# Kernel optimization log

Measured on AMD Instinct MI355X. Metric: run time of the kernel, lower is better.

## Reference

```python
"""Hybrid bidirectional encoder block with parallel head groups (Hymba-style).

One layer:
  h  = RMSNorm(x)
  z  = h @ W_in                       -> [q | k | v | u] column partition
  ya = 2-D neighbourhood attention(q, k, v)   (16 heads x 64, QK-norm, 2-D rel-pos bias)
  ys = bidirectional S5 (u)           (64 channel groups x 16, 64-dim complex state per group) + GELU + GLU
  x  = x + concat(RMSNorm(ya), RMSNorm(ys)) @ W_out
  x  = x + SwiGLU(RMSNorm(x))

Inputs: x [BATCH, SEQ, D_MODEL] float32 plus per-layer parameters stacked on a leading DEPTH axis.
Output: [BATCH, SEQ, D_MODEL].
"""
import math
import jax, jax.numpy as jnp
from jax import lax

D_MODEL = 2048
BATCH = 4
SEQ = 4096
DEPTH = 1

GRID_W = 64
WIN_H = 8
WIN_W = 16
ATTN_WIDTH = D_MODEL // 2
SSM_WIDTH = D_MODEL - ATTN_WIDTH
MIX_WIDTH = ATTN_WIDTH + SSM_WIDTH
HEAD_DIM = 64
N_HEADS = ATTN_WIDTH // HEAD_DIM
SSM_GROUP_CH = 16
SSM_GROUPS = SSM_WIDTH // SSM_GROUP_CH
SSM_STATE = 64
N_DIRS = 2
D_FF = ((8 * D_MODEL + 3 * 256 - 1) // (3 * 256)) * 256
IN_WIDTH = 3 * ATTN_WIDTH + SSM_WIDTH
RMS_EPS = 1e-6
NEG_INF = -1e30


def rmsnorm(x, g):
    xf = x.astype(jnp.float32)
    y = xf * lax.rsqrt(jnp.mean(xf * xf, axis=-1, keepdims=True) + RMS_EPS)
    return (y * g.astype(jnp.float32)).astype(x.dtype)


def neighbourhood_attention(q, k, v, q_gain, k_gain, rpb):
    """q,k,v: [B, S, H, Dh]; rpb: [H, 2*WIN_H-1, 2*WIN_W-1]. Returns [B, S, H*Dh]."""
    b, s, h, dh = q.shape
    rows = s // GRID_W
    kh = min(WIN_H, rows)
    q = rmsnorm(q, q_gain)
    k = rmsnorm(k, k_gain)
    qg = q.reshape(b, rows, GRID_W, h, dh)
    kg = k.reshape(b, rows, GRID_W, h, dh)
    vg = v.reshape(b, rows, GRID_W, h, dh)
    r_idx = jnp.arange(rows)
    row_start = jnp.clip(r_idx - kh // 2, 0, rows - kh)
    key_rows = row_start[:, None] + jnp.arange(kh)[None, :]
    k_blk = kg[:, key_rows]
    v_blk = vg[:, key_rows]
    c_idx = jnp.arange(GRID_W)
    col_start = jnp.clip(c_idx - WIN_W // 2, 0, GRID_W - WIN_W)
    col_in = (c_idx[None, :] >= col_start[:, None]) & (c_idx[None, :] < col_start[:, None] + WIN_W)
    dr_idx = key_rows - r_idx[:, None] + (WIN_H - 1)
    dc_idx = jnp.clip(c_idx[None, :] - c_idx[:, None], -(WIN_W - 1), WIN_W - 1) + (WIN_W - 1)
    bias = rpb[:, dr_idx[:, None, :, None], dc_idx[None, :, None, :]].astype(jnp.float32)
    scale = 1.0 / math.sqrt(dh)
    scores = jnp.einsum('brqhd,brikhd->bhrqik', qg, k_blk).astype(jnp.float32) * scale
    scores = jnp.where(col_in[None, None, None, :, None, :], scores + bias[None], NEG_INF)
    p = jax.nn.softmax(scores.reshape(b, h, rows, GRID_W, kh * GRID_W), axis=-1)
    p = p.reshape(b, h, rows, GRID_W, kh, GRID_W).astype(v.dtype)
    out = jnp.einsum('bhrqik,brikhd->brqhd', p, v_blk)
    return out.reshape(b, s, h * dh)


def _linear_recurrence(e1, e2):
    a1, b1 = e1
    a2, b2 = e2
    return a2 * a1, a2 * b1 + b2


def s5_bidirectional(u, a_re, a_im, b_re, b_im, c_re, c_im, log_step, d_skip, w_glu, b_glu):
    """u: [B, S, SSM_WIDTH]. a_*: [2, G, P]; b_*: [2, G, P, C]; c_*: [2, G, C, P];
    log_step: [2, G]; d_skip: [SSM_WIDTH]; w_glu: [SSM_WIDTH, SSM_WIDTH]; b_glu: [SSM_WIDTH]."""
    b, s, _ = u.shape
    ug = u.astype(jnp.float32).reshape(b, s, SSM_GROUPS, SSM_GROUP_CH)
    uc = lax.complex(ug, jnp.zeros_like(ug))
    y = jnp.zeros_like(ug)
    for d in range(N_DIRS):
        lam = lax.complex(jnp.minimum(a_re[d].astype(jnp.float32), -1e-4), a_im[d].astype(jnp.float32))
        dt = jnp.exp(log_step[d].astype(jnp.float32))[:, None]
        lam_bar = jnp.exp(lam * dt)
        b_mat = lax.complex(b_re[d].astype(jnp.float32), b_im[d].astype(jnp.float32))
        b_bar = ((lam_bar - 1.0) / lam)[:, :, None] * b_mat
        c_mat = lax.complex(c_re[d].astype(jnp.float32), c_im[d].astype(jnp.float32))
        bu = jnp.einsum('bsgc,gpc->bsgp', uc, b_bar)
        a_seq = jnp.broadcast_to(lam_bar[None, None], (1, s, SSM_GROUPS, SSM_STATE))
        _, states = lax.associative_scan(_linear_recurrence, (a_seq, bu), reverse=(d == 1), axis=1)
        y = y + jnp.real(jnp.einsum('bsgp,gcp->bsgc', states, c_mat))
    y = y.reshape(b, s, SSM_WIDTH) + d_skip.astype(jnp.float32) * ug.reshape(b, s, SSM_WIDTH)
    y = jax.nn.gelu(y.astype(u.dtype))
    return y * jax.nn.sigmoid(y @ w_glu + b_glu)


def setup_inputs(seed: int = 0) -> dict:
    key = jax.random.key(seed)
    ks = jax.random.split(key, 24)
    f32 = jnp.float32
    L, G, P, C = DEPTH, SSM_GROUPS, SSM_STATE, SSM_GROUP_CH
    nrm = lambda k, shp, sc: jax.random.normal(k, shp, f32) * sc
    a_im_base = jnp.pi * jnp.arange(P, dtype=f32)
    return {
        "x": jax.random.normal(ks[0], (BATCH, SEQ, D_MODEL), f32),
        "g_mix": 1.0 + nrm(ks[1], (L, D_MODEL), 0.05),
        "w_in": nrm(ks[2], (L, D_MODEL, IN_WIDTH), D_MODEL ** -0.5),
        "q_gain": 1.0 + nrm(ks[3], (L, HEAD_DIM), 0.05),
        "k_gain": 1.0 + nrm(ks[4], (L, HEAD_DIM), 0.05),
        "rpb": nrm(ks[5], (L, N_HEADS, 2 * WIN_H - 1, 2 * WIN_W - 1), 0.5),
        "ssm_a_re": -0.5 + nrm(ks[6], (L, N_DIRS, G, P), 0.01),
        "ssm_a_im": a_im_base + nrm(ks[7], (L, N_DIRS, G, P), 0.01),
        "ssm_b_re": nrm(ks[8], (L, N_DIRS, G, P, C), (2 * C) ** -0.5),
        "ssm_b_im": nrm(ks[9], (L, N_DIRS, G, P, C), (2 * C) ** -0.5),
        "ssm_c_re": nrm(ks[10], (L, N_DIRS, G, C, P), (2 * P) ** -0.5),
        "ssm_c_im": nrm(ks[11], (L, N_DIRS, G, C, P), (2 * P) ** -0.5),
        "ssm_log_step": jax.random.uniform(ks[12], (L, N_DIRS, G), f32, math.log(1e-3), math.log(1e-1)),
        "ssm_d": nrm(ks[13], (L, SSM_WIDTH), 1.0),
        "w_glu": nrm(ks[14], (L, SSM_WIDTH, SSM_WIDTH), SSM_WIDTH ** -0.5),
        "b_glu": nrm(ks[15], (L, SSM_WIDTH), 0.02),
        "g_out_attn": 1.0 + nrm(ks[16], (L, ATTN_WIDTH), 0.05),
        "g_out_ssm": 1.0 + nrm(ks[17], (L, SSM_WIDTH), 0.05),
        "w_out": nrm(ks[18], (L, MIX_WIDTH, D_MODEL), MIX_WIDTH ** -0.5),
        "g_ffn": 1.0 + nrm(ks[19], (L, D_MODEL), 0.05),
        "w_ffn_gate": nrm(ks[20], (L, D_MODEL, D_FF), D_MODEL ** -0.5),
        "w_ffn_up": nrm(ks[21], (L, D_MODEL, D_FF), D_MODEL ** -0.5),
        "w_ffn_down": nrm(ks[22], (L, D_FF, D_MODEL), D_FF ** -0.5),
    }


def reference(x, g_mix, w_in, q_gain, k_gain, rpb, ssm_a_re, ssm_a_im, ssm_b_re, ssm_b_im,
              ssm_c_re, ssm_c_im, ssm_log_step, ssm_d, w_glu, b_glu, g_out_attn, g_out_ssm,
              w_out, g_ffn, w_ffn_gate, w_ffn_up, w_ffn_down):
    b, s, _ = x.shape
    for l in range(DEPTH):
        h = rmsnorm(x, g_mix[l])
        z = h @ w_in[l]
        q, k, v, u = jnp.split(z, [ATTN_WIDTH, 2 * ATTN_WIDTH, 3 * ATTN_WIDTH], axis=-1)
        q = q.reshape(b, s, N_HEADS, HEAD_DIM)
        k = k.reshape(b, s, N_HEADS, HEAD_DIM)
        v = v.reshape(b, s, N_HEADS, HEAD_DIM)
        ya = neighbourhood_attention(q, k, v, q_gain[l], k_gain[l], rpb[l])
        ys = s5_bidirectional(u, ssm_a_re[l], ssm_a_im[l], ssm_b_re[l], ssm_b_im[l],
                              ssm_c_re[l], ssm_c_im[l], ssm_log_step[l], ssm_d[l],
                              w_glu[l], b_glu[l])
        y = jnp.concatenate([rmsnorm(ya, g_out_attn[l]), rmsnorm(ys, g_out_ssm[l])], axis=-1)
        x = x + y @ w_out[l]
        h = rmsnorm(x, g_ffn[l])
        x = x + (jax.nn.silu(h @ w_ffn_gate[l]) * (h @ w_ffn_up[l])) @ w_ffn_down[l]
    return x
```

## Files before the change

### kernel.hip

```cpp
#include <hip/hip_runtime.h>
#include <cstdio>
#include <cstdint>

#define DUP_PHASE (-1)
#ifndef MK_N_LAUNCHES
#define MK_N_LAUNCHES 1
#endif

#define GAS __attribute__((address_space(1)))
#define LAS __attribute__((address_space(3)))
typedef unsigned short bf16_t;
typedef short bf16x8 __attribute__((ext_vector_type(8)));
typedef short s16x4 __attribute__((ext_vector_type(4)));
typedef float f32x4 __attribute__((ext_vector_type(4)));
typedef float f32x2 __attribute__((ext_vector_type(2)));
typedef unsigned u32x4 __attribute__((ext_vector_type(4)));
typedef unsigned u32x2 __attribute__((ext_vector_type(2)));

constexpr int BATCH = 4, SEQ = 4096, DM = 2048, M = BATCH * SEQ;
constexpr int AW = 1024, SW = 1024, NH = 16, HD = 64, NQKV = 3 * AW, INW = 4096, DFF = 5632;
constexpr int GRIDW = 64, NROWS = SEQ / GRIDW;
constexpr int SG = 64, SC = 16, SP = 64;
constexpr int CL = 32, NCH = SEQ / CL, RCH = M / CL;
constexpr int KS5 = CL * SC + 256;
constexpr float RMS_EPS = 1e-6f;
constexpr int NPHASE = 7;

constexpr size_t MiB = 1u << 20;
constexpr size_t WS_CTL = 0, CTL_ZERO_BYTES = 65536;
constexpr size_t WS_WIN = 1 * MiB, WS_WGLU = 17 * MiB, WS_WOUT = 19 * MiB, WS_WGU = 27 * MiB, WS_WD = 71 * MiB;
constexpr size_t WS_WST = 93 * MiB, WS_TW = 109 * MiB, WS_LAML = 157 * MiB;
constexpr size_t WS_XN = 158 * MiB;
constexpr size_t WS_BIG = 222 * MiB;
constexpr size_t WS_A5 = WS_BIG + 96 * MiB, WS_E = WS_BIG + 144 * MiB;
constexpr size_t WS_YAYS = 398 * MiB, WS_SSQ = 462 * MiB, WS_YG = 464 * MiB, WS_END = 496 * MiB;
constexpr size_t WS_SSQA16 = WS_SSQ, WS_SSQA = WS_SSQ + 1 * MiB, WS_SSQS4 = WS_SSQA + 65536, WS_SSQX8 = WS_SSQS4 + 4 * 65536, WS_SSQ0 = WS_SSQX8 + 8 * 65536;
static_assert(WS_SSQ0 + 65536 <= WS_END, "ssq");
constexpr int CW_BAR = 4096;
static_assert((size_t)(CW_BAR + 3456) * 4 <= CTL_ZERO_BYTES, "ctl");

constexpr int RING_BYTES = 131072;
constexpr int MISC_OFF = 143360;
constexpr int LDS_BYTES = 147456;

__device__ __forceinline__ unsigned cvt_pk_bf16(float lo, float hi) { unsigned r; asm volatile("v_cvt_pk_bf16_f32 %0, %1, %2" : "=v"(r) : "v"(lo), "v"(hi)); return r; }
__device__ __forceinline__ float bf_lo(unsigned w) { return __uint_as_float(w << 16); }
__device__ __forceinline__ float bf_hi(unsigned w) { return __uint_as_float(w & 0xffff0000u); }
__device__ __forceinline__ float fast_rcp(float x) { return __builtin_amdgcn_rcpf(x); }
__device__ __forceinline__ float fast_exp2(float x) { return __builtin_amdgcn_exp2f(x); }
__device__ __forceinline__ float sigmoidf_(float x) { return fast_rcp(1.0f + fast_exp2(-1.44269504089f * x)); }
__device__ __forceinline__ float gelu_tanh(float x) { const float t = x * (1.0f + 0.044715f * x * x); return x * fast_rcp(1.0f + fast_exp2(-2.30220818f * t)); }
__device__ __forceinline__ float wave_sum(float v) {
#pragma unroll
    for (int o = 1; o < 64; o <<= 1) v += __shfl_xor(v, o);
    return v;
}

namespace pg8 {
constexpr int BM = 256, BK = 64, HALF = 128, HTB = HALF * BK * 2, NXCD = 8, WGM = 8;
__host__ __device__ __forceinline__ int lds_byte(int r, int c) { const int st = (r >> 4) * 2 + (c >> 5), rr = r & 15, cc = c & 31, ob = rr * 64 + cc * 2; return st * 1024 + (ob ^ (((ob >> 9) & 1) << 5)); }
__host__ __device__ __forceinline__ void stage_rc(int b, int& R, int& C) { const int st = b / 1024, sb = b % 1024, swz = sb ^ (((sb >> 9) & 1) << 5); R = (st >> 1) * 16 + swz / 64; C = (st & 1) * 32 + (swz % 64) / 2; }
__host__ __device__ __forceinline__ int perm32(int rho) { const int n = rho >> 4, i = rho & 15; return 8 * (i >> 2) + 4 * n + (i & 3); }

struct Unit { int pm, pn, g, kh; };
struct Gemm { const bf16_t* A; const bf16_t* Bt; int lda, ldb, K; size_t sA, sB; };

struct StaticOrder {
    int nM, nN, nwg, G, c;
    __device__ void init(int M_, int N_, int G_, int c_) { nM = M_ / BM; nN = N_ / BM; nwg = nM * nN; G = G_; c = c_; }
    __device__ bool next(int i, Unit& u) const {
        const long L = (long)i * G + c; if (L >= nwg) return false;
        int wgid = (int)L; { const int q = nwg / NXCD, r = nwg % NXCD, xcd = wgid % NXCD, off = wgid / NXCD; wgid = (xcd < r ? xcd * (q + 1) : r * (q + 1) + (xcd - r) * q) + off; }
        const int nig = WGM * nN, gid = wgid / nig, fm = gid * WGM, gsz = (nM - fm) < WGM ? (nM - fm) : WGM;
        u.pm = fm + ((wgid % nig) % gsz); u.pn = (wgid % nig) / gsz; u.g = 0; u.kh = 0; return true;
    }
};
struct SplitKOrder {
    StaticOrder so;
    __device__ bool next(int i, Unit& u) const { if (!so.next(i >> 1, u)) return false; u.kh = i & 1; return true; }
};
struct ListOrder {
    int n; Unit u0, u1;
    __device__ bool next(int i, Unit& u) const { if (i >= n) return false; u = i == 0 ? u0 : u1; return true; }
};
struct BatchOrder {
    int nM, nN, nwg, G, c;
    __device__ void init(int nM_, int nN_, int nb, int G_, int c_) { nM = nM_; nN = nN_; nwg = nM * nN * nb; G = G_; c = c_; }
    __device__ bool next(int i, Unit& u) const {
        const long L = (long)i * G + c; if (L >= nwg) return false;
        const int l = (int)L; u.pn = l % nN; u.pm = (l / nN) % nM; u.g = (l / (nN * nM)) % SG; u.kh = 0; return true;
    }
};

template <class Epi, class Sched>
__device__ __forceinline__ void gemm_phase(LAS unsigned char* lds, const Gemm g, const Sched& S, const Epi& E) {
    int tid = threadIdx.x; asm volatile("" : "+v"(tid));
    const int wid = __builtin_amdgcn_readfirstlane(tid >> 6), lane = tid & 63, wr = wid >> 2, wc = wid & 3, fr = lane & 15, fq = lane >> 4;
    const int K = g.K, nt = K / BK;
    unsigned voffA[2], voffB[2];
#pragma unroll
    for (int i = 0; i < 2; ++i) { int R, C; stage_rc(tid * 16 + i * 8192, R, C); const int Rb = Epi::PERM ? ((R & ~31) + perm32(R & 31)) : R;
        voffA[i] = (unsigned)(R * g.lda + C) * 2u; voffB[i] = (unsigned)(Rb * g.ldb + C) * 2u; }
    const size_t kstep = (size_t)(BK * 2);
    const size_t hstepA = (size_t)HALF * g.lda * 2, hstepB = (size_t)HALF * g.ldb * 2;
    const unsigned ldsw = (unsigned)wid * 1024u;
    const int aoff = lds_byte(wr * 64 + fr, fq * 8), boff = lds_byte(wc * 32 + fr, fq * 8);
#define PG8_SA(b, h) (((b) * 2 + (h)) * HTB)
#define PG8_SB(b, h) ((4 + (b) * 2 + (h)) * HTB)
#define PG8_STAGE(bufoff, gbase, voff) do { _Pragma("unroll") for (int _i = 0; _i < 2; ++_i) \
        __builtin_amdgcn_global_load_lds((const unsigned*)((const char*)(gbase) + (voff)[_i]), (LAS unsigned*)(lds + (bufoff) + ldsw + _i * 8192), 16, 0, 0); } while (0)
#define PG8_LDA(dst, b, h) do { _Pragma("unroll") for (int m = 0; m < 4; ++m) _Pragma("unroll") for (int k = 0; k < 2; ++k) dst[m][k] = *(const LAS bf16x8*)(lds + PG8_SA(b, h) + aoff + m * 2048 + k * 1024); } while (0)
#define PG8_LDB(dst, b, h) do { _Pragma("unroll") for (int n = 0; n < 2; ++n) _Pragma("unroll") for (int k = 0; k < 2; ++k) dst[n][k] = *(const LAS bf16x8*)(lds + PG8_SB(b, h) + boff + n * 2048 + k * 1024); } while (0)
#define PG8_MMA(ai, bj, At, Bt) do { __builtin_amdgcn_s_setprio(1); _Pragma("unroll") for (int m = 0; m < 4; ++m) _Pragma("unroll") for (int n = 0; n < 2; ++n) _Pragma("unroll") for (int k = 0; k < 2; ++k) \
        acc[ai][bj][m][n] = __builtin_amdgcn_mfma_f32_16x16x32_bf16(Bt[n][k], At[m][k], acc[ai][bj][m][n], 0, 0, 0); __builtin_amdgcn_s_setprio(0); } while (0)
#define PG8_WAIT_V(n) asm volatile("s_waitcnt vmcnt(" #n ")" ::: "memory")
#define PG8_WAIT_L(n) asm volatile("s_waitcnt lgkmcnt(" #n ")" ::: "memory")
#define PG8_BAR __builtin_amdgcn_s_barrier()
#define PG8_SCHED __builtin_amdgcn_sched_barrier(0)
    Unit cur, nxt; int ui = 0;
    if (!S.next(0, cur)) return;
    f32x4 acc[2][2][4][2];
#pragma unroll
    for (int a = 0; a < 2; ++a)
#pragma unroll
        for (int b = 0; b < 2; ++b)
#pragma unroll
            for (int m = 0; m < 4; ++m)
#pragma unroll
                for (int n = 0; n < 2; ++n) acc[a][b][m][n] = (f32x4){0.f, 0.f, 0.f, 0.f};
    bf16x8 At[4][2], B0[2][2], B1[2][2];
    const char* cA = (const char*)g.A + ((size_t)cur.g * g.sA + (size_t)cur.pm * BM * g.lda + (size_t)cur.kh * K) * 2;
    const char* cB = (const char*)g.Bt + ((size_t)cur.g * g.sB + (size_t)cur.pn * BM * g.ldb + (size_t)cur.kh * K) * 2;
    PG8_STAGE(PG8_SB(0, 0), cB, voffB); PG8_STAGE(PG8_SB(0, 1), cB + hstepB, voffB); PG8_STAGE(PG8_SA(0, 0), cA, voffA); PG8_STAGE(PG8_SA(0, 1), cA + hstepA, voffA);
    if (wr == 1) PG8_BAR;
    PG8_WAIT_V(2); PG8_BAR;
    PG8_STAGE(PG8_SB(1, 0), cB + kstep, voffB); PG8_STAGE(PG8_SA(1, 0), cA + kstep, voffA); PG8_STAGE(PG8_SB(1, 1), cB + hstepB + kstep, voffB);
    PG8_WAIT_V(6); PG8_BAR;
    for (;;) {
        const bool has_next = S.next(ui + 1, nxt);
        const char* nA = has_next ? (const char*)g.A + ((size_t)nxt.g * g.sA + (size_t)nxt.pm * BM * g.lda + (size_t)nxt.kh * K) * 2 : cA;
        const char* nB = has_next ? (const char*)g.Bt + ((size_t)nxt.g * g.sB + (size_t)nxt.pn * BM * g.ldb + (size_t)nxt.kh * K) * 2 : cB;
        for (int t = 0; t < nt; t += 2) {
            const bool last = (t == nt - 2);
            const char* a1 = cA + (size_t)(t + 1) * kstep;
            const char* a2 = last ? nA : cA + (size_t)(t + 2) * kstep; const char* b2 = last ? nB : cB + (size_t)(t + 2) * kstep;
            const char* a3 = a2 + kstep; const char* b3 = b2 + kstep;
            PG8_LDB(B0, 0, 0); PG8_LDB(B1, 0, 1); PG8_SCHED; PG8_LDA(At, 0, 0); PG8_STAGE(PG8_SA(1, 1), a1 + hstepA, voffA);
            PG8_WAIT_V(8); PG8_WAIT_L(0); PG8_BAR; PG8_MMA(0, 0, At, B0); PG8_MMA(0, 1, At, B1); PG8_BAR; PG8_SCHED;
            PG8_LDA(At, 0, 1); PG8_STAGE(PG8_SB(0, 0), b2, voffB); PG8_STAGE(PG8_SB(0, 1), b2 + hstepB, voffB); PG8_STAGE(PG8_SA(0, 0), a2, voffA);
            PG8_WAIT_V(8); PG8_WAIT_L(0); PG8_BAR; PG8_MMA(1, 0, At, B0); PG8_MMA(1, 1, At, B1); PG8_BAR; PG8_SCHED;
            PG8_LDB(B0, 1, 0); PG8_LDB(B1, 1, 1); PG8_SCHED; PG8_LDA(At, 1, 0); PG8_STAGE(PG8_SA(0, 1), a2 + hstepA, voffA);
            PG8_WAIT_V(8); PG8_WAIT_L(0); PG8_BAR; PG8_MMA(0, 0, At, B0); PG8_MMA(0, 1, At, B1); PG8_BAR; PG8_SCHED;
            PG8_LDA(At, 1, 1); PG8_STAGE(PG8_SB(1, 0), b3, voffB); PG8_STAGE(PG8_SB(1, 1), b3 + hstepB, voffB); PG8_STAGE(PG8_SA(1, 0), a3, voffA);
            PG8_WAIT_V(8); PG8_WAIT_L(0); PG8_BAR; PG8_MMA(1, 0, At, B0); PG8_MMA(1, 1, At, B1); PG8_BAR; PG8_SCHED;
        }
        if (wr == 0) PG8_BAR;
        E(acc, cur, wr, wc, fr, fq);
        if (!has_next) break;
        if (!(Epi::KSPLIT && cur.kh == 0)) {
#pragma unroll
        for (int a = 0; a < 2; ++a)
#pragma unroll
            for (int b = 0; b < 2; ++b)
#pragma unroll
                for (int m = 0; m < 4; ++m)
#pragma unroll
                    for (int n = 0; n < 2; ++n) acc[a][b][m][n] = (f32x4){0.f, 0.f, 0.f, 0.f};
        }
        cur = nxt; cA = nA; cB = nB; ++ui;
        if (wr == 1) PG8_BAR;
    }
    PG8_WAIT_V(0);
    PG8_BAR;
#undef PG8_SA
#undef PG8_SB
#undef PG8_STAGE
#undef PG8_LDA
#undef PG8_LDB
#undef PG8_MMA
#undef PG8_WAIT_V
#undef PG8_WAIT_L
#undef PG8_BAR
#undef PG8_SCHED
}

__device__ __forceinline__ u32x4 pack8(const f32x4 a, const f32x4 b) { u32x4 w; w.x = cvt_pk_bf16(a[0], a[1]); w.y = cvt_pk_bf16(a[2], a[3]); w.z = cvt_pk_bf16(b[0], b[1]); w.w = cvt_pk_bf16(b[2], b[3]); return w; }

struct EpiZ {
    static constexpr bool PERM = true, KSPLIT = false;
    bf16_t* QKV; bf16_t* A5; const float* qg; const float* kg; LAS float* X; const float* ssq0;
    __device__ __forceinline__ void operator()(f32x4 (&acc)[2][2][4][2], const Unit& u, int wr, int wc, int fr, int fq) const {
        float rs0[2][4];
#pragma unroll
        for (int ai = 0; ai < 2; ++ai)
#pragma unroll
            for (int m = 0; m < 4; ++m) rs0[ai][m] = __builtin_amdgcn_rsqf(ssq0[u.pm * BM + ai * HALF + wr * 64 + m * 16 + fr] * (1.0f / DM) + RMS_EPS);
        if (u.pn < 8) {
#pragma unroll
            for (int ai = 0; ai < 2; ++ai)
#pragma unroll
                for (int m = 0; m < 4; ++m)
#pragma unroll
                    for (int bj = 0; bj < 2; ++bj) { const f32x4 a0 = acc[ai][bj][m][0], a1 = acc[ai][bj][m][1];
                        float ss = (a0[0] * a0[0] + a0[1] * a0[1]) + (a0[2] * a0[2] + a0[3] * a0[3]) + (a1[0] * a1[0] + a1[1] * a1[1]) + (a1[2] * a1[2] + a1[3] * a1[3]);
                        ss += __shfl_xor(ss, 16); ss += __shfl_xor(ss, 32);
                        if (fq == 0) X[(ai * HALF + wr * 64 + m * 16 + fr) * 8 + bj * 4 + wc] = ss; }
            asm volatile("s_waitcnt lgkmcnt(0)" ::: "memory"); __builtin_amdgcn_s_barrier(); asm volatile("" ::: "memory");
            const float* gp = (u.pn < 4 ? qg : kg) + ((wc & 1) * 32 + 8 * fq); const float gs = u.pn < 4 ? 0.125f * 1.44269504089f : 1.0f;
            const f32x4 g0 = *(const f32x4*)gp * gs, g1 = *(const f32x4*)(gp + 4) * gs;
#pragma unroll
            for (int ai = 0; ai < 2; ++ai)
#pragma unroll
                for (int m = 0; m < 4; ++m) { const int rl = ai * HALF + wr * 64 + m * 16 + fr, row = u.pm * BM + rl;
#pragma unroll
                    for (int bj = 0; bj < 2; ++bj) { const f32x2 pr = *(const LAS f32x2*)(X + rl * 8 + bj * 4 + (wc & 2)); const float r0 = rs0[ai][m], rn = r0 * __builtin_amdgcn_rsqf((pr.x + pr.y) * (r0 * r0) * (1.0f / HD) + RMS_EPS);
                        const int c8 = u.pn * BM + bj * HALF + wc * 32 + 8 * fq;
                        *(u32x4*)(QKV + (size_t)row * NQKV + c8) = pack8(acc[ai][bj][m][0] * g0 * rn, acc[ai][bj][m][1] * g1 * rn); } }
            return;
        }
#pragma unroll
        for (int ai = 0; ai < 2; ++ai)
#pragma unroll
            for (int m = 0; m < 4; ++m) { const int row = u.pm * BM + ai * HALF + wr * 64 + m * 16 + fr;
#pragma unroll
                for (int bj = 0; bj < 2; ++bj) { const int c8 = u.pn * BM + bj * HALF + wc * 32 + 8 * fq; const u32x4 w = pack8(acc[ai][bj][m][0] * rs0[ai][m], acc[ai][bj][m][1] * rs0[ai][m]);
                    if (u.pn < 12) *(u32x4*)(QKV + (size_t)row * NQKV + c8) = w;
                    else { const int ch = c8 - NQKV, gg = ch >> 4, c0 = ch & 15, R = row >> 5, s = row & 31; *(u32x4*)(A5 + ((size_t)gg * RCH + R) * KS5 + s * SC + c0) = w; } } }
    }
};
struct EpiE {
    static constexpr bool PERM = false, KSPLIT = false;
    float* E;
    __device__ __forceinline__ void operator()(f32x4 (&acc)[2][2][4][2], const Unit& u, int wr, int wc, int fr, int fq) const {
#pragma unroll
        for (int ai = 0; ai < 2; ++ai)
#pragma unroll
            for (int m = 0; m < 4; ++m) { const int R = u.pm * BM + ai * HALF + wr * 64 + m * 16 + fr; float* rowp = E + ((size_t)u.g * RCH + R) * 256 + wc * 32 + 4 * fq;
#pragma unroll
                for (int bj = 0; bj < 2; ++bj)
#pragma unroll
                    for (int n = 0; n < 2; ++n) *(f32x4*)(rowp + bj * HALF + n * 16) = acc[ai][bj][m][n]; }
    }
};
struct EpiS5Out {
    static constexpr bool PERM = true, KSPLIT = false;
    bf16_t* Yg;
    __device__ __forceinline__ void operator()(f32x4 (&acc)[2][2][4][2], const Unit& u, int wr, int wc, int fr, int fq) const {
#pragma unroll
        for (int ai = 0; ai < 2; ++ai)
#pragma unroll
            for (int m = 0; m < 4; ++m) { const int R = u.pm * BM + ai * HALF + wr * 64 + m * 16 + fr;
#pragma unroll
                for (int bj = 0; bj < 2; ++bj) { const int n8 = u.pn * BM + bj * HALF + wc * 32 + 8 * fq, s = n8 >> 4, c0 = n8 & 15;
                    f32x4 v0 = acc[ai][bj][m][0], v1 = acc[ai][bj][m][1];
#pragma unroll
                    for (int e = 0; e < 4; ++e) { v0[e] = gelu_tanh(v0[e]); v1[e] = gelu_tanh(v1[e]); }
                    *(u32x4*)(Yg + (size_t)(R * CL + s) * SW + u.g * SC + c0) = pack8(v0, v1); } }
    }
};
struct EpiGlu {
    static constexpr bool PERM = true, KSPLIT = false;
    const bf16_t* Yg; const float* bias; bf16_t* YAYS; float* ssq4; LAS float* X;
    __device__ __forceinline__ void operator()(f32x4 (&acc)[2][2][4][2], const Unit& u, int wr, int wc, int fr, int fq) const {
        const int c8b = u.pn * BM + wc * 32 + 8 * fq;
        f32x4 bv[2][2];
#pragma unroll
        for (int bj = 0; bj < 2; ++bj)
#pragma unroll
            for (int n = 0; n < 2; ++n) bv[bj][n] = *(const f32x4*)(bias + c8b + bj * HALF + 4 * n);
#pragma unroll
        for (int ai = 0; ai < 2; ++ai) {
            u32x4 yv[4][2];
#pragma unroll
            for (int m = 0; m < 4; ++m)
#pragma unroll
                for (int bj = 0; bj < 2; ++bj) yv[m][bj] = *(const u32x4*)(Yg + (size_t)(u.pm * BM + ai * HALF + wr * 64 + m * 16 + fr) * SW + c8b + bj * HALF);
#pragma unroll
            for (int m = 0; m < 4; ++m) { const int row = u.pm * BM + ai * HALF + wr * 64 + m * 16 + fr; float ss = 0.f;
#pragma unroll
                for (int bj = 0; bj < 2; ++bj) { const int c8 = c8b + bj * HALF; const u32x4 y = yv[m][bj];
                    const f32x4 a0 = acc[ai][bj][m][0] + bv[bj][0], a1 = acc[ai][bj][m][1] + bv[bj][1];
                    f32x4 v0, v1;
                    v0[0] = bf_lo(y.x) * sigmoidf_(a0[0]); v0[1] = bf_hi(y.x) * sigmoidf_(a0[1]); v0[2] = bf_lo(y.y) * sigmoidf_(a0[2]); v0[3] = bf_hi(y.y) * sigmoidf_(a0[3]);
                    v1[0] = bf_lo(y.z) * sigmoidf_(a1[0]); v1[1] = bf_hi(y.z) * sigmoidf_(a1[1]); v1[2] = bf_lo(y.w) * sigmoidf_(a1[2]); v1[3] = bf_hi(y.w) * sigmoidf_(a1[3]);
#pragma unroll
                    for (int e = 0; e < 4; ++e) ss += v0[e] * v0[e] + v1[e] * v1[e];
                    *(u32x4*)(YAYS + (size_t)row * DM + AW + c8) = pack8(v0, v1); }
                ss += __shfl_xor(ss, 16); ss += __shfl_xor(ss, 32);
                if (fq == 0) X[(ai * HALF + wr * 64 + m * 16 + fr) * 4 + wc] = ss; }
            asm volatile("" ::: "memory"); }
        asm volatile("s_waitcnt lgkmcnt(0)" ::: "memory"); __builtin_amdgcn_s_barrier(); asm volatile("" ::: "memory");
        if (wc == 0 && fq == 0) {
#pragma unroll
            for (int ai = 0; ai < 2; ++ai)
#pragma unroll
                for (int m = 0; m < 4; ++m) { const int rl = ai * HALF + wr * 64 + m * 16 + fr; const f32x4 p = *(const LAS f32x4*)(X + rl * 4);
                    ssq4[(size_t)u.pn * M + u.pm * BM + rl] = (p[0] + p[1]) + (p[2] + p[3]); } }
    }
};
struct EpiRes1 {
    static constexpr bool PERM = true, KSPLIT = true;
    const bf16_t* xb; bf16_t* XB; const float* ssqa; const float* ssqs4; float* ssqx8; LAS float* X;
    __device__ __forceinline__ void operator()(f32x4 (&acc)[2][2][4][2], const Unit& u, int wr, int wc, int fr, int fq) const {
        if (u.kh == 0) {
#pragma unroll
        for (int ai = 0; ai < 2; ++ai)
#pragma unroll
            for (int m = 0; m < 4; ++m) { const int row = u.pm * BM + ai * HALF + wr * 64 + m * 16 + fr;
                const float sq = (ssqs4[row] + ssqs4[M + row]) + (ssqs4[2 * M + row] + ssqs4[3 * M + row]);
                const float ra = __builtin_amdgcn_rsqf(ssqa[row] * (1.0f / AW) + RMS_EPS), rs = __builtin_amdgcn_rsqf(sq * (1.0f / SW) + RMS_EPS), f = ra * fast_rcp(rs);
#pragma unroll
                for (int bj = 0; bj < 2; ++bj)
#pragma unroll
                    for (int n = 0; n < 2; ++n) acc[ai][bj][m][n] *= f; }
        return; }
        float rsv[2][4];
#pragma unroll
        for (int ai = 0; ai < 2; ++ai)
#pragma unroll
            for (int m = 0; m < 4; ++m) { const int row = u.pm * BM + ai * HALF + wr * 64 + m * 16 + fr;
                const float sq = (ssqs4[row] + ssqs4[M + row]) + (ssqs4[2 * M + row] + ssqs4[3 * M + row]); rsv[ai][m] = __builtin_amdgcn_rsqf(sq * (1.0f / SW) + RMS_EPS); }
#pragma unroll
        for (int am = 0; am < 4; ++am) { const int ai = am >> 1, mb = (am & 1) * 2;
            u32x4 xv[2][2];
#pragma unroll
            for (int mm = 0; mm < 2; ++mm)
#pragma unroll
                for (int bj = 0; bj < 2; ++bj) xv[mm][bj] = *(const u32x4*)(xb + (size_t)(u.pm * BM + ai * HALF + wr * 64 + (mb + mm) * 16 + fr) * DM + u.pn * BM + bj * HALF + wc * 32 + 8 * fq);
#pragma unroll
            for (int mm = 0; mm < 2; ++mm) { const int m = mb + mm; const int row = u.pm * BM + ai * HALF + wr * 64 + m * 16 + fr; float ss = 0.f; const float rs = rsv[ai][m];
#pragma unroll
                for (int bj = 0; bj < 2; ++bj) { const size_t off = (size_t)row * DM + u.pn * BM + bj * HALF + wc * 32 + 8 * fq;
                    const u32x4 x4 = xv[mm][bj]; f32x4 x0, x1; x0[0] = bf_lo(x4.x); x0[1] = bf_hi(x4.x); x0[2] = bf_lo(x4.y); x0[3] = bf_hi(x4.y); x1[0] = bf_lo(x4.z); x1[1] = bf_hi(x4.z); x1[2] = bf_lo(x4.w); x1[3] = bf_hi(x4.w);
                    const f32x4 v0 = x0 + acc[ai][bj][m][0] * rs, v1 = x1 + acc[ai][bj][m][1] * rs;
#pragma unroll
                    for (int e = 0; e < 4; ++e) ss += v0[e] * v0[e] + v1[e] * v1[e];
                    *(u32x4*)(XB + off) = pack8(v0, v1); }
                ss += __shfl_xor(ss, 16); ss += __shfl_xor(ss, 32);
                if (fq == 0) X[(ai * HALF + wr * 64 + m * 16 + fr) * 4 + wc] = ss; }
            asm volatile("" ::: "memory"); }
        asm volatile("s_waitcnt lgkmcnt(0)" ::: "memory"); __builtin_amdgcn_s_barrier(); asm volatile("" ::: "memory");
        if (wc == 0 && fq == 0) {
#pragma unroll
            for (int ai = 0; ai < 2; ++ai)
#pragma unroll
                for (int m = 0; m < 4; ++m) { const int rl = ai * HALF + wr * 64 + m * 16 + fr; const f32x4 p = *(const LAS f32x4*)(X + rl * 4);
                    ssqx8[(size_t)u.pn * M + u.pm * BM + rl] = (p[0] + p[1]) + (p[2] + p[3]); } }
    }
};
struct EpiSwiGLU {
    static constexpr bool PERM = true, KSPLIT = false;
    bf16_t* H; const float* ssqx8;
    __device__ __forceinline__ void operator()(f32x4 (&acc)[2][2][4][2], const Unit& u, int wr, int wc, int fr, int fq) const {
        float rsv[2][4];
#pragma unroll
        for (int ai = 0; ai < 2; ++ai)
#pragma unroll
            for (int m = 0; m < 4; ++m) { const int row = u.pm * BM + ai * HALF + wr * 64 + m * 16 + fr; float sq = 0.f;
#pragma unroll
                for (int t = 0; t < 8; ++t) sq += ssqx8[(size_t)t * M + row];
                rsv[ai][m] = __builtin_amdgcn_rsqf(sq * (1.0f / DM) + RMS_EPS); }
#pragma unroll
        for (int ai = 0; ai < 2; ++ai)
#pragma unroll
            for (int m = 0; m < 4; ++m) { const int row = u.pm * BM + ai * HALF + wr * 64 + m * 16 + fr; const float rs = rsv[ai][m];
                const float nrs = rs * -1.44269504089f, rs2 = rs * rs; f32x4 hv[2];
#pragma unroll
                for (int n = 0; n < 2; ++n)
#pragma unroll
                    for (int hf = 0; hf < 2; ++hf) { const f32x2 ga = (f32x2){acc[ai][0][m][n][2 * hf], acc[ai][0][m][n][2 * hf + 1]}, ua = (f32x2){acc[ai][1][m][n][2 * hf], acc[ai][1][m][n][2 * hf + 1]};
                        const f32x2 t = ga * nrs; f32x2 ev; ev.x = fast_exp2(t.x); ev.y = fast_exp2(t.y);
                        const f32x2 dv = ev + 1.0f; f32x2 rv; rv.x = fast_rcp(dv.x); rv.y = fast_rcp(dv.y);
                        const f32x2 hh = ((ga * ua) * rs2) * rv; hv[n][2 * hf] = hh.x; hv[n][2 * hf + 1] = hh.y; }
                *(u32x4*)(H + (size_t)row * DFF + u.pn * HALF + wc * 32 + 8 * fq) = pack8(hv[0], hv[1]); }
    }
};
struct EpiRes2 {
    static constexpr bool PERM = true, KSPLIT = false;
    float* out; const bf16_t* XB;
    __device__ __forceinline__ void operator()(f32x4 (&acc)[2][2][4][2], const Unit& u, int wr, int wc, int fr, int fq) const {
#pragma unroll
        for (int ai = 0; ai < 2; ++ai) {
            u32x4 xb[4][2];
#pragma unroll
            for (int m = 0; m < 4; ++m)
#pragma unroll
                for (int bj = 0; bj < 2; ++bj) xb[m][bj] = *(const u32x4*)(XB + (size_t)(u.pm * BM + ai * HALF + wr * 64 + m * 16 + fr) * DM + u.pn * BM + wc * 32 + 8 * fq + bj * HALF);
#pragma unroll
            for (int m = 0; m < 4; ++m) { const size_t roff = (size_t)(u.pm * BM + ai * HALF + wr * 64 + m * 16 + fr) * DM + u.pn * BM + wc * 32 + 8 * fq;
#pragma unroll
                for (int bj = 0; bj < 2; ++bj) { const size_t off = roff + bj * HALF; const u32x4 x4 = xb[m][bj];
                    f32x4 v0, v1; v0[0] = bf_lo(x4.x); v0[1] = bf_hi(x4.x); v0[2] = bf_lo(x4.y); v0[3] = bf_hi(x4.y); v1[0] = bf_lo(x4.z); v1[1] = bf_hi(x4.z); v1[2] = bf_lo(x4.w); v1[3] = bf_hi(x4.w);
                    *(f32x4*)(out + off) = v0 + acc[ai][bj][m][0]; *(f32x4*)(out + off + 4) = v1 + acc[ai][bj][m][1]; } }
            asm volatile("" ::: "memory"); }
    }
};
}

#define RLX_AGENT __ATOMIC_RELAXED, __HIP_MEMORY_SCOPE_AGENT
#define XB_TMO      128
#define XB_XCNT(j)  (256  + 64 * (j))
#define XB_XSUB(j)  (1280 + 64 * (j))
#define XB_XGEN(j)  (2304 + 64 * (j))
#define XB_TOP      3328
#define XB_TOPGEN   3392
#define XCD_BAR_WORDS 3456
#define XB_SPIN_CAP (1u << 24)
__device__ __forceinline__ unsigned xb_ld(unsigned* p)              { return __hip_atomic_load(p, __ATOMIC_RELAXED, __HIP_MEMORY_SCOPE_AGENT); }
__device__ __forceinline__ unsigned xb_add(unsigned* p, unsigned v) { return __hip_atomic_fetch_add(p, v, __ATOMIC_RELAXED, __HIP_MEMORY_SCOPE_AGENT); }
__device__ __forceinline__ unsigned xb_xcc_id() { return (unsigned)__builtin_amdgcn_s_getreg((3 << 11) | 20) & 0xFu; }
#define XB_SPIN(cond, bar) do { unsigned _sp = 0; while (cond) { __builtin_amdgcn_s_sleep(1); \
    if ((++_sp & 255u) == 0u) { if (xb_ld(&(bar)[XB_TMO])) break; if (_sp > XB_SPIN_CAP) { atomicAdd(&(bar)[XB_TMO], 1u); break; } } } } while (0)
struct XcdBarrier { unsigned* bar; unsigned x; volatile LAS unsigned* st; };
__device__ __forceinline__ XcdBarrier xcd_barrier_post(unsigned* bar, volatile LAS unsigned* st) {
    XcdBarrier b; b.bar = bar; b.x = xb_xcc_id(); b.st = st;
    if (threadIdx.x == 0) (void)xb_add(&bar[XB_XCNT(b.x)], 1u);
    return b;
}
__device__ __forceinline__ void xcd_barrier_complete(unsigned* bar, unsigned x, unsigned& nloc, unsigned& nx) {
    const unsigned G = gridDim.x * gridDim.y * gridDim.z;
    unsigned sum, cnt, mine, sp = 0u;
    for (;;) {
        sum = 0u; cnt = 0u; mine = 0u;
#pragma unroll
        for (unsigned j = 0; j < 16; ++j) { const unsigned c = xb_ld(&bar[XB_XCNT(j)]); sum += c; cnt += (c > 0u) ? 1u : 0u; mine = (j == x) ? c : mine; }
        if (sum == G) break;
        __builtin_amdgcn_s_sleep(1);
        if ((++sp & 255u) == 0u) { if (xb_ld(&bar[XB_TMO])) break; if (sp > XB_SPIN_CAP) { atomicAdd(&bar[XB_TMO], 1u); break; } }
    }
    nloc = mine > 0u ? mine : 1u; nx = cnt > 0u ? cnt : 1u;
}
__device__ __forceinline__ void xcd_barrier(const XcdBarrier& b) {
    asm volatile("s_waitcnt vmcnt(0)" ::: "memory");
    __syncthreads();
    if (threadIdx.x == 0) {
        unsigned* bar = b.bar;
        __builtin_amdgcn_s_waitcnt(0);
        unsigned nloc = b.st[0], nx = b.st[1];
        if (nloc == 0u) { xcd_barrier_complete(bar, b.x, nloc, nx); b.st[0] = nloc; b.st[1] = nx; }
        const unsigned old = xb_add(&bar[XB_XSUB(b.x)], 1u);
        const unsigned gen = old / nloc;
        if (old + 1u == (gen + 1u) * nloc) {
            __builtin_amdgcn_fence(__ATOMIC_RELEASE, "agent");
            asm volatile("s_waitcnt vmcnt(0)" ::: "memory");
            const unsigned og = xb_add(&bar[XB_TOP], 1u);
            const unsigned tg = og / nx;
            if (og + 1u == (tg + 1u) * nx) xb_add(&bar[XB_TOPGEN], 1u);
            else XB_SPIN(xb_ld(&bar[XB_TOPGEN]) == tg, bar);
            __builtin_amdgcn_fence(__ATOMIC_ACQUIRE, "agent");
            xb_add(&bar[XB_XGEN(b.x)], 1u);
            asm volatile("s_waitcnt vmcnt(0)" ::: "memory");
        } else {
            XB_SPIN(xb_ld(&bar[XB_XGEN(b.x)]) == gen, bar);
            __builtin_amdgcn_fence(__ATOMIC_ACQUIRE, "agent");
            asm volatile("s_waitcnt vmcnt(0)" ::: "memory");
        }
    }
    __syncthreads();
}

struct Args { const float* in[23]; float* out; unsigned char* ws; int ph_lo, ph_hi, li, dup; };
enum { I_X = 0, I_GMIX, I_WIN, I_QG, I_KG, I_RPB, I_ARE, I_AIM, I_BRE, I_BIM, I_CRE, I_CIM, I_LS, I_D, I_WGLU, I_BGLU, I_GOA, I_GOS, I_WOUT, I_GFFN, I_WG, I_WU, I_WD };

#define LDS_WAIT() asm volatile("s_waitcnt lgkmcnt(0)" ::: "memory")

__device__ __forceinline__ void p0_transpose_item(const float* W, int N, const float* kscale, bf16_t* WT, int ldd, int drow0, int k0, int n0, int lane) {
    const int c = lane >> 3, n4 = (lane & 7) * 4;
    const float* src = W + (size_t)(k0 + 8 * c) * N + n0 + n4;
    f32x4 v[2][8];
#pragma unroll
    for (int h = 0; h < 2; ++h)
#pragma unroll
        for (int i = 0; i < 8; ++i) v[h][i] = __builtin_nontemporal_load((const f32x4*)(src + (size_t)i * N + 32 * h));
    if (kscale) { const f32x4 s0 = *(const f32x4*)(kscale + k0 + 8 * c), s1 = *(const f32x4*)(kscale + k0 + 8 * c + 4);
#pragma unroll
        for (int h = 0; h < 2; ++h)
#pragma unroll
            for (int i = 0; i < 8; ++i) v[h][i] *= (i < 4 ? s0[i & 3] : s1[i & 3]); }
#pragma unroll
    for (int h = 0; h < 2; ++h)
#pragma unroll
        for (int e = 0; e < 4; ++e) { u32x4 o; o.x = cvt_pk_bf16(v[h][0][e], v[h][1][e]); o.y = cvt_pk_bf16(v[h][2][e], v[h][3][e]); o.z = cvt_pk_bf16(v[h][4][e], v[h][5][e]); o.w = cvt_pk_bf16(v[h][6][e], v[h][7][e]);
            *(u32x4*)(WT + (size_t)(drow0 + 32 * h + n4 + e) * ldd + k0 + 8 * c) = o; }
}

__device__ __forceinline__ void dsincos(double a, double& s, double& c) {
    const double k = __builtin_rint(a * 0.63661977236758134308);
    double r = __builtin_fma(-k, 1.57079632679489655800e+00, a);
    r = __builtin_fma(-k, 6.12323399573676603587e-17, r);
    const double r2 = r * r;
    double sp = -7.6471637318198164759e-13; sp = sp * r2 + 1.6059043836821614599e-10; sp = sp * r2 - 2.5052108385441718775e-08; sp = sp * r2 + 2.7557319223985890653e-06;
    sp = sp * r2 - 1.9841269841269841270e-04; sp = sp * r2 + 8.3333333333333333333e-03; sp = sp * r2 - 1.6666666666666666667e-01; sp = sp * r2 * r + r;
    double cp = 4.7794773323873852974e-14; cp = cp * r2 - 1.1470745597729724714e-11; cp = cp * r2 + 2.0876756987868098979e-09; cp = cp * r2 - 2.7557319223985890653e-07;
    cp = cp * r2 + 2.4801587301587301587e-05; cp = cp * r2 - 1.3888888888888888889e-03; cp = cp * r2 + 4.1666666666666666667e-02; cp = cp * r2 - 0.5; cp = cp * r2 + 1.0;
    const int q = (int)((long long)k) & 3;
    s = (q == 0) ? sp : (q == 1) ? cp : (q == 2) ? -sp : -cp;
    c = (q == 0) ? cp : (q == 1) ? -sp : (q == 2) ? -cp : sp;
}

struct S5Params { f32x4 br4, bi4, cr4, ci4; float are, aim, ls; };
__device__ __forceinline__ void p0_s5_params(const Args& a, int g, int tid, S5Params& P) {
    const float* a_re = a.in[I_ARE]; const float* a_im = a.in[I_AIM]; const float* b_re = a.in[I_BRE]; const float* b_im = a.in[I_BIM];
    const float* c_re = a.in[I_CRE]; const float* c_im = a.in[I_CIM]; const float* lstep = a.in[I_LS];
#pragma unroll
    for (int j = 0; j < 4; ++j) { const int i = tid + 512 * j, c = i & 15, p = (i >> 4) & 63, d = i >> 10;
        const size_t bi = (((size_t)d * SG + g) * SP + p) * SC + c, ci = (((size_t)d * SG + g) * SC + c) * SP + p;
        P.br4[j] = b_re[bi]; P.bi4[j] = b_im[bi]; P.cr4[j] = c_re[ci]; P.ci4[j] = c_im[ci]; }
    { const int p = tid & 63, d = (tid >> 6) & 1; P.are = a_re[(d * SG + g) * SP + p]; P.aim = a_im[(d * SG + g) * SP + p]; P.ls = lstep[d * SG + g]; }
}
__device__ __forceinline__ void p0_s5_tables(const Args& a, LAS unsigned char* lds, int g, int q, int tid, const S5Params& P) {
    LAS f32x2* LP = (LAS f32x2*)lds;
    LAS float* Bb = (LAS float*)(lds + 33792);
    LAS f32x2* Cm = (LAS f32x2*)(lds + 50176);
    LAS float* Kt = (LAS float*)(lds + 66560);
    const float* dsk = a.in[I_D];
    unsigned char* ws = a.ws;
    __syncthreads();
    LAS f32x2* Fp = (LAS f32x2*)(Kt);
    if (tid < 128) { const int p = tid & 63, d = tid >> 6;
        const double lre = (double)fminf(P.are, -1e-4f), lim = (double)P.aim, dt = exp((double)P.ls);
        const double mag = exp(lre * dt); double sn, cs; dsincos(lim * dt, sn, cs);
        const double lr = mag * cs, li = mag * sn;
        const double nr = lr - 1.0, ni = li, den = 1.0 / (lre * lre + lim * lim);
        Fp[d * 64 + p] = (f32x2){(float)((nr * lre + ni * lim) * den), (float)((ni * lre - nr * lim) * den)};
        double wr_ = 1.0, wi_ = 0.0;
        for (int tau = 0; tau <= CL; ++tau) { LP[(d * 64 + p) * 33 + tau] = (f32x2){(float)wr_, (float)wi_}; const double t_ = wr_ * lr - wi_ * li; wi_ = wr_ * li + wi_ * lr; wr_ = t_; } }
    __syncthreads();
#pragma unroll
    for (int j = 0; j < 4; ++j) { const int i = tid + 512 * j, c = i & 15, p = (i >> 4) & 63, d = i >> 10; const f32x2 f = Fp[d * 64 + p];
        Bb[(d * 64 + p) * 32 + c] = f.x * P.br4[j] - f.y * P.bi4[j]; Bb[(d * 64 + p) * 32 + 16 + c] = f.x * P.bi4[j] + f.y * P.br4[j];
        Cm[i] = (f32x2){P.cr4[j], P.ci4[j]}; }
    __syncthreads();
    if (q == 0 && tid < 128) { const int p = tid & 63, d = tid >> 6; ((f32x2*)(ws + WS_LAML))[(g * 2 + d) * SP + p] = LP[(d * 64 + p) * 33 + CL]; }
    { const int wv = __builtin_amdgcn_readfirstlane(tid >> 6), l = tid & 63, c16 = l & 15, g4 = l >> 4;
#pragma unroll 1
      for (int d = 0; d < 2; ++d) {
        bf16x8 Bf[4];
#pragma unroll
        for (int ks = 0; ks < 4; ++ks) { float v[8];
#pragma unroll
            for (int j = 0; j < 8; ++j) v[j] = Bb[(d * 64 + 32 * (ks & 1) + 8 * g4 + j) * 32 + (ks >> 1) * 16 + c16];
            u32x4 w; w.x = cvt_pk_bf16(v[0], v[1]); w.y = cvt_pk_bf16(v[2], v[3]); w.z = cvt_pk_bf16(v[4], v[5]); w.w = cvt_pk_bf16(v[6], v[7]); Bf[ks] = __builtin_bit_cast(bf16x8, w); }
#pragma unroll 1
        for (int tt = 0; tt < 4; ++tt) { const int tau = wv + 8 * tt;
            f32x4 acc = (f32x4){0.f, 0.f, 0.f, 0.f};
#pragma unroll
            for (int ks = 0; ks < 2; ++ks) { float gr[8], gi[8];
#pragma unroll
                for (int j = 0; j < 8; ++j) { const int p = 32 * ks + 8 * g4 + j; const f32x2 cm = Cm[(d * 64 + p) * 16 + c16], lp = LP[(d * 64 + p) * 33 + tau];
                    gr[j] = cm.x * lp.x - cm.y * lp.y; gi[j] = -(cm.x * lp.y + cm.y * lp.x); }
                u32x4 wr_, wi_; wr_.x = cvt_pk_bf16(gr[0], gr[1]); wr_.y = cvt_pk_bf16(gr[2], gr[3]); wr_.z = cvt_pk_bf16(gr[4], gr[5]); wr_.w = cvt_pk_bf16(gr[6], gr[7]);
                wi_.x = cvt_pk_bf16(gi[0], gi[1]); wi_.y = cvt_pk_bf16(gi[2], gi[3]); wi_.z = cvt_pk_bf16(gi[4], gi[5]); wi_.w = cvt_pk_bf16(gi[6], gi[7]);
                acc = __builtin_amdgcn_mfma_f32_16x16x32_bf16(__builtin_bit_cast(bf16x8, wr_), Bf[ks], acc, 0, 0, 0);
                acc = __builtin_amdgcn_mfma_f32_16x16x32_bf16(__builtin_bit_cast(bf16x8, wi_), Bf[2 + ks], acc, 0, 0, 0); }
#pragma unroll
            for (int e = 0; e < 4; ++e) Kt[((d * 32 + tau) * 16 + 4 * g4 + e) * 16 + c16] = acc[e]; } } }
    __syncthreads();
    { const int d = q >> 1, ri = q & 1, p = tid >> 3, s0 = (tid & 7) * 4;
      bf16_t* dst = (bf16_t*)(ws + WS_WST) + ((size_t)g * 256 + q * 64 + p) * 512 + s0 * 16;
      float bx_[16], by_[16];
#pragma unroll
      for (int e = 0; e < 16; ++e) { bx_[e] = Bb[(d * 64 + p) * 32 + e]; by_[e] = Bb[(d * 64 + p) * 32 + 16 + e]; }
#pragma unroll
      for (int sp = 0; sp < 4; ++sp) { const int pw = d == 0 ? (CL - 1 - (s0 + sp)) : (s0 + sp); const f32x2 lp = LP[(d * 64 + p) * 33 + pw]; float v[16];
#pragma unroll
          for (int e = 0; e < 16; ++e) v[e] = ri == 0 ? (lp.x * bx_[e] - lp.y * by_[e]) : (lp.x * by_[e] + lp.y * bx_[e]);
          u32x4 w0, w1; w0.x = cvt_pk_bf16(v[0], v[1]); w0.y = cvt_pk_bf16(v[2], v[3]); w0.z = cvt_pk_bf16(v[4], v[5]); w0.w = cvt_pk_bf16(v[6], v[7]);
          w1.x = cvt_pk_bf16(v[8], v[9]); w1.y = cvt_pk_bf16(v[10], v[11]); w1.z = cvt_pk_bf16(v[12], v[13]); w1.w = cvt_pk_bf16(v[14], v[15]);
          *(u32x4*)(dst + sp * 16) = w0; *(u32x4*)(dst + sp * 16 + 8) = w1; } }
    { const int c = tid & 15, s = 8 * q + ((tid >> 4) & 7), hi2 = tid >> 7;
      bf16_t* dst = (bf16_t*)(ws + WS_TW) + ((size_t)g * 512 + s * 16 + c) * KS5;
      const float dsv = dsk[g * SC + c];
#pragma unroll 1
      for (int it = 0; it < 8; ++it) { const int sp = hi2 + 4 * it; f32x4 v[4];
          const LAS f32x4* k0 = (const LAS f32x4*)(Kt + ((sp <= s ? (s - sp) : (32 + sp - s)) * 16 + c) * 16);
#pragma unroll
          for (int e = 0; e < 4; ++e) v[e] = k0[e];
          if (sp == s) { const LAS f32x4* k1 = (const LAS f32x4*)(Kt + (32 * 16 + c) * 16);
#pragma unroll
              for (int e = 0; e < 4; ++e) v[e] += k1[e];
#pragma unroll
              for (int e = 0; e < 4; ++e)
#pragma unroll
                  for (int k = 0; k < 4; ++k) v[e][k] += (c == 4 * e + k) ? dsv : 0.f; }
          u32x4 w0, w1; w0.x = cvt_pk_bf16(v[0][0], v[0][1]); w0.y = cvt_pk_bf16(v[0][2], v[0][3]); w0.z = cvt_pk_bf16(v[1][0], v[1][1]); w0.w = cvt_pk_bf16(v[1][2], v[1][3]);
          w1.x = cvt_pk_bf16(v[2][0], v[2][1]); w1.y = cvt_pk_bf16(v[2][2], v[2][3]); w1.z = cvt_pk_bf16(v[3][0], v[3][1]); w1.w = cvt_pk_bf16(v[3][2], v[3][3]);
          *(u32x4*)(dst + sp * 16) = w0; *(u32x4*)(dst + sp * 16 + 8) = w1; }
      { const int d = hi2 >> 1, ri = hi2 & 1, pw = d == 0 ? (s + 1) : (CL - s);
#pragma unroll 1
        for (int pb = 0; pb < 8; ++pb) { float v[8];
#pragma unroll
            for (int e = 0; e < 8; ++e) { const int p = 8 * pb + e; const f32x2 cm = Cm[(d * 64 + p) * 16 + c], lp = LP[(d * 64 + p) * 33 + pw];
                v[e] = ri == 0 ? (cm.x * lp.x - cm.y * lp.y) : -(cm.x * lp.y + cm.y * lp.x); }
            u32x4 w; w.x = cvt_pk_bf16(v[0], v[1]); w.y = cvt_pk_bf16(v[2], v[3]); w.z = cvt_pk_bf16(v[4], v[5]); w.w = cvt_pk_bf16(v[6], v[7]);
            *(u32x4*)(dst + 512 + hi2 * 64 + 8 * pb) = w; } } }
    __syncthreads();
}

__device__ __forceinline__ void p0_prologue(const Args& a, LAS unsigned char* lds, int vcu, int G, int tid) {
    asm volatile("" : "+v"(tid));
    const int wave = __builtin_amdgcn_readfirstlane(tid >> 6), lane = tid & 63;
    unsigned char* ws = a.ws;
    S5Params P5; p0_s5_params(a, (vcu < SG * 4 ? vcu : SG * 4 - 1) >> 2, tid, P5);
    if (vcu & 1) { for (int it = vcu; it < SG * 4; it += G) { if (it != vcu) p0_s5_params(a, it >> 2, tid, P5); p0_s5_tables(a, lds, it >> 2, it & 3, tid, P5); } }
    const int gw = vcu * 8 + wave, NGW = G * 8;
    constexpr int I_IN = (DM / 64) * (INW / 64), I_GL = (SW / 64) * (SW / 64), I_OUT = (DM / 64) * (DM / 64), I_GU = (DM / 64) * (DFF / 64), I_DN = (DFF / 64) * (DM / 64);
    constexpr int NITEMS = I_IN + I_GL + I_OUT + 2 * I_GU + I_DN;
    for (int it = gw; it < NITEMS; it += NGW) {
        int r = it;
        if (r < I_IN) { const int nb = INW / 64, kb = r / nb, n0 = (r % nb) * 64; p0_transpose_item(a.in[I_WIN], INW, a.in[I_GMIX], (bf16_t*)(ws + WS_WIN), DM, n0, kb * 64, n0, lane); continue; } r -= I_IN;
        if (r < I_GL) { const int nb = SW / 64, kb = r / nb, n0 = (r % nb) * 64; p0_transpose_item(a.in[I_WGLU], SW, nullptr, (bf16_t*)(ws + WS_WGLU), SW, n0, kb * 64, n0, lane); continue; } r -= I_GL;
        if (r < I_OUT) { const int nb = DM / 64, kb = r / nb, n0 = (r % nb) * 64, k0 = kb * 64;
            p0_transpose_item(a.in[I_WOUT], DM, k0 < AW ? a.in[I_GOA] : a.in[I_GOS] - AW, (bf16_t*)(ws + WS_WOUT), DM, n0, k0, n0, lane); continue; } r -= I_OUT;
        if (r < 2 * I_GU) { const int up = r >= I_GU; if (up) r -= I_GU; const int nb = DFF / 64, kb = r / nb, n0 = (r % nb) * 64;
            p0_transpose_item(up ? a.in[I_WU] : a.in[I_WG], DFF, a.in[I_GFFN], (bf16_t*)(ws + WS_WGU), DM, 256 * (n0 >> 7) + (n0 & 127) + (up ? 128 : 0), kb * 64, n0, lane); continue; } r -= 2 * I_GU;
        { const int nb = DM / 64, kb = r / nb, n0 = (r % nb) * 64; p0_transpose_item(a.in[I_WD], DM, nullptr, (bf16_t*)(ws + WS_WD), DFF, n0, kb * 64, n0, lane); }
    }
    const float* x = a.in[I_X]; bf16_t* XN = (bf16_t*)(ws + WS_XN); float* ssq0 = (float*)(ws + WS_SSQ0);
    for (int m = gw; m < M; m += 2 * NGW) { const int m1 = m + NGW < M ? m + NGW : m;
        const f32x4* xr0 = (const f32x4*)(x + (size_t)m * DM) + lane; const f32x4* xr1 = (const f32x4*)(x + (size_t)m1 * DM) + lane; f32x4 v0[8], v1[8]; float s0 = 0.f, s1 = 0.f;
#pragma unroll
        for (int j = 0; j < 8; ++j) { v0[j] = __builtin_nontemporal_load(xr0 + 64 * j); v1[j] = __builtin_nontemporal_load(xr1 + 64 * j); }
        u32x2* o0 = (u32x2*)(XN + (size_t)m * DM) + lane; u32x2* o1 = (u32x2*)(XN + (size_t)m1 * DM) + lane;
#pragma unroll
        for (int j = 0; j < 8; ++j) { s0 += (v0[j][0] * v0[j][0] + v0[j][1] * v0[j][1]) + (v0[j][2] * v0[j][2] + v0[j][3] * v0[j][3]); s1 += (v1[j][0] * v1[j][0] + v1[j][1] * v1[j][1]) + (v1[j][2] * v1[j][2] + v1[j][3] * v1[j][3]);
            u32x2 w; w.x = cvt_pk_bf16(v0[j][0], v0[j][1]); w.y = cvt_pk_bf16(v0[j][2], v0[j][3]); o0[64 * j] = w;
            u32x2 w2; w2.x = cvt_pk_bf16(v1[j][0], v1[j][1]); w2.y = cvt_pk_bf16(v1[j][2], v1[j][3]); o1[64 * j] = w2; }
        s0 = wave_sum(s0); s1 = wave_sum(s1);
        if (lane == 0) { ssq0[m] = s0; ssq0[m1] = s1; }
    }
    if (!(vcu & 1)) { for (int it = vcu; it < SG * 4; it += G) { if (it != vcu) p0_s5_params(a, it >> 2, tid, P5); p0_s5_tables(a, lds, it >> 2, it & 3, tid, P5); } }
}

constexpr int ATT_PF = 6;
constexpr int KROW = 144, AROW = 160;
constexpr int AHEAD = 64 * AROW;
constexpr int ABUF = 2 * AHEAD;
constexpr int ABUF2 = 2 * ABUF;
constexpr int ATT_RPB_OFF = 2 * ABUF2;
static_assert(ATT_RPB_OFF + 16 * 465 * 4 <= MISC_OFF, "attention LDS");

__device__ __forceinline__ void attn_phase(const Args& a, LAS unsigned char* lds, volatile LAS unsigned* MISC, int vcu, int G, int has_g2, int tid) {
    asm volatile("" : "+v"(tid));
    const int wave = __builtin_amdgcn_readfirstlane(tid >> 6), lane = tid & 63, ql = lane & 15, g4 = lane >> 4;
    const bf16_t* QKV = (const bf16_t*)(a.ws + WS_BIG); bf16_t* YAYS = (bf16_t*)(a.ws + WS_YAYS); float* ssqa16 = (float*)(a.ws + WS_SSQA16);
    LAS float* rpbL = (LAS float*)(lds + ATT_RPB_OFF);
    for (int i = tid; i < 16 * 465; i += 512) rpbL[i] = a.in[I_RPB][i] * 1.44269504089f;
    const int j = wave & 3, hsel = wave >> 2;
    const int cq = 16 * j + ql, cs = min(max(cq - 8, 0), GRIDW - 16), wb = (j == 0) ? 0 : (j == 1) ? 8 : (j == 2) ? 24 : 32;
    int it_lo, it_hi, it_step;
    if (G == 256) { const int x_ = vcu >> 5, k_ = vcu & 15; it_step = 16; if (has_g2) { it_lo = x_ * 256 + 208 + k_; it_hi = x_ * 256 + 256; } else { it_lo = x_ * 256 + k_; it_hi = x_ * 256 + 208; } }
    else { it_lo = vcu; it_hi = BATCH * NROWS * 8; it_step = G; }
#define ATT_FETCH(dst) do { if (tid == 0) { const int nx_ = ((dst) == 20) ? it_lo : item + it_step; MISC[dst] = (unsigned)(nx_ < it_hi ? nx_ : -1); } } while (0)
    int item = 0;
    ATT_FETCH(20);
    __syncthreads();
    item = __builtin_amdgcn_readfirstlane((int)MISC[20]);
    const int skey = tid >> 3, sch = tid & 7;
    const unsigned ldstK = (unsigned)(skey * KROW + sch * 16), ldstV = (unsigned)(skey * AROW + sch * 16);
    u32x4 R[4][4];
#define ATT_UN(it_) ((((it_) >> 8) << 5) | ((it_) & 31))
#define ATT_HP(it_) (((it_) >> 5) & 7)
#define ATT_BASE(it_) (QKV + ((size_t)(ATT_UN(it_) >> 6) * SEQ + 64 * min(max((ATT_UN(it_) & 63) - 4, 0), NROWS - 8) + skey) * NQKV + AW + 128 * ATT_HP(it_) + 8 * sch)
#define ATT_SRC2(base_, s_, rr_, i_) ((base_) + (size_t)((((s_) & 3) * 2) + (rr_)) * 64 * NQKV + ((s_) < 4 ? 0 : AW) + 64 * (i_))
#define ATT_LOAD(slot_, base_, s_) do { _Pragma("unroll") for (int rr_ = 0; rr_ < 2; ++rr_) _Pragma("unroll") for (int i_ = 0; i_ < 2; ++i_) R[slot_][rr_ * 2 + i_] = *(const u32x4*)ATT_SRC2(base_, s_, rr_, i_); } while (0)
    if (item >= 0) { const bf16_t* kb0 = ATT_BASE(item);
#pragma unroll
        for (int p = 0; p < 3; ++p) ATT_LOAD(p, kb0, p);
    }
    while (item >= 0) {
        const int un_ = ATT_UN(item), b = un_ >> 6, r = un_ & 63, hp = ATT_HP(item), h = 2 * hp + hsel, row_start = min(max(r - 4, 0), NROWS - 8);
        ATT_FETCH(21);
        const size_t tq = (size_t)b * SEQ + 64 * r + cq;
        bf16x8 Qf[2];
        { const u32x4* qp = (const u32x4*)(QKV + tq * NQKV + 64 * h + 8 * g4); Qf[0] = __builtin_bit_cast(bf16x8, qp[0]); Qf[1] = __builtin_bit_cast(bf16x8, qp[4]); }
        const LAS float* bl = rpbL + h * 465 + (row_start - r + 7) * 31 + (wb + 4 * g4 - cq + 15);
        f32x4 S[8][2]; bf16x8 Pf[8]; f32x4 O[4]; float sum = 0.f; int nitem = -1;
        const bf16_t* kcur = ATT_BASE(item); const bf16_t* knxt = kcur;
#pragma unroll
        for (int dt = 0; dt < 4; ++dt) O[dt] = (f32x4){0.f, 0.f, 0.f, 0.f};
#pragma unroll
        for (int st = 0; st < 8; ++st) {
            LAS unsigned char* buf = lds + (st & 1) * ABUF2;
            { const unsigned ld_ = st < 4 ? ldstK : ldstV;
#pragma unroll
              for (int rr = 0; rr < 2; ++rr) { *(LAS u32x4*)(buf + rr * ABUF + ld_) = R[st & 3][rr * 2]; *(LAS u32x4*)(buf + rr * ABUF + AHEAD + ld_) = R[st & 3][rr * 2 + 1]; } }
            if (st + 3 < 8) ATT_LOAD((st + 3) & 3, kcur, st + 3); else ATT_LOAD((st + 3) & 3, knxt, st + 3 - 8);
            asm volatile("s_waitcnt lgkmcnt(0)" ::: "memory"); __builtin_amdgcn_s_barrier(); asm volatile("" ::: "memory");
            if (st == 0) { nitem = __builtin_amdgcn_readfirstlane((int)MISC[21]); const int ni_ = nitem >= 0 ? nitem : item; knxt = ATT_BASE(ni_); }
#pragma unroll
            for (int rr = 0; rr < 2; ++rr) {
                const LAS unsigned char* hb = buf + rr * ABUF + hsel * AHEAD;
                if (st < 4) {
                    const int kr = 2 * st + rr;
#pragma unroll
                    for (int t = 0; t < 2; ++t) {
                        const LAS unsigned char* kp = hb + (wb + 16 * t + ql) * KROW + g4 * 16;
                        const bf16x8 k0 = *(const LAS bf16x8*)kp, k1 = *(const LAS bf16x8*)(kp + 64);
                        f32x4 acc = (f32x4){0.f, 0.f, 0.f, 0.f};
                        acc = __builtin_amdgcn_mfma_f32_16x16x32_bf16(k0, Qf[0], acc, 0, 0, 0);
                        acc = __builtin_amdgcn_mfma_f32_16x16x32_bf16(k1, Qf[1], acc, 0, 0, 0);
#pragma unroll
                        for (int e = 0; e < 4; ++e) { const int ck = wb + 16 * t + 4 * g4 + e;
                            const float bias = bl[kr * 31 + 16 * t + e];
                            acc[e] = (ck >= cs && ck < cs + 16) ? acc[e] + bias : -1e30f; }
                        S[kr][t] = acc; }
                } else {
                    const int kr = 2 * (st - 4) + rr;
                    const LAS unsigned char* rp = hb + (wb + 4 * g4 + ((lane & 15) >> 2)) * AROW + (lane & 3) * 8;
#pragma unroll
                    for (int dt = 0; dt < 4; ++dt) {
                        const s16x4 lo = __builtin_amdgcn_ds_read_tr16_b64_v4i16((LAS s16x4*)(rp + dt * 32));
                        const s16x4 hi = __builtin_amdgcn_ds_read_tr16_b64_v4i16((LAS s16x4*)(rp + 16 * AROW + dt * 32));
                        const bf16x8 av = (bf16x8){lo[0], lo[1], lo[2], lo[3], hi[0], hi[1], hi[2], hi[3]};
                        O[dt] = __builtin_amdgcn_mfma_f32_16x16x32_bf16(av, Pf[kr], O[dt], 0, 0, 0); }
                }
            }
            if (st == 3) {
#pragma unroll
                for (int k2 = 0; k2 < 8; ++k2) { f32x4 p0, p1;
#pragma unroll
                    for (int e = 0; e < 4; ++e) { p0[e] = fast_exp2(S[k2][0][e]); p1[e] = fast_exp2(S[k2][1][e]); sum += p0[e] + p1[e]; }
                    Pf[k2] = __builtin_bit_cast(bf16x8, pg8::pack8(p0, p1)); }
                sum += __shfl_xor(sum, 16); sum += __shfl_xor(sum, 32);
            }
        }
        const float inv = fast_rcp(sum); float ssq_acc = 0.f;
        bf16_t* op = YAYS + tq * DM + 64 * h + 4 * g4;
#pragma unroll
        for (int dt = 0; dt < 4; ++dt) { const f32x4 o = O[dt] * inv; ssq_acc += (o[0] * o[0] + o[1] * o[1]) + (o[2] * o[2] + o[3] * o[3]);
            u32x2 w; w.x = cvt_pk_bf16(o[0], o[1]); w.y = cvt_pk_bf16(o[2], o[3]); *(u32x2*)(op + 16 * dt) = w; }
        ssq_acc += __shfl_xor(ssq_acc, 16); ssq_acc += __shfl_xor(ssq_acc, 32);
        if (g4 == 0) ssqa16[tq * 16 + h] = ssq_acc;
        item = nitem;
    }
#undef ATT_FETCH
#undef ATT_BASE
#undef ATT_SRC2
#undef ATT_LOAD
#undef ATT_UN
#undef ATT_HP
}

__device__ __forceinline__ void scan_chain(const Args& a, int g, int pm, int tid) {
    asm volatile("" : "+v"(tid));
    if (tid >= 256) return;
    const float* E = (const float*)(a.ws + WS_E); bf16_t* A5 = (bf16_t*)(a.ws + WS_A5); const f32x2* LAML = (const f32x2*)(a.ws + WS_LAML);
    const int p = tid & 63, d = (tid >> 6) & 1, b = 2 * pm + (tid >> 7);
    const f32x2 lam = LAML[(g * 2 + d) * SP + p];
    float xr = 0.f, xi = 0.f;
    const size_t R0 = (size_t)g * RCH + b * NCH;
#pragma unroll 1
    for (int rd = 0; rd < NCH / 32; ++rd) { float er[32], ei[32];
#pragma unroll
        for (int j = 0; j < 32; ++j) { const int kk = rd * 32 + j, k = d == 0 ? kk : NCH - 1 - kk; const float* ep = E + (R0 + k) * 256 + d * 128 + p; er[j] = ep[0]; ei[j] = ep[64]; }
#pragma unroll
        for (int j = 0; j < 32; ++j) { const int kk = rd * 32 + j, k = d == 0 ? kk : NCH - 1 - kk;
            bf16_t* ap = A5 + (R0 + k) * KS5 + 512 + d * 128 + p; ap[0] = (bf16_t)(cvt_pk_bf16(xr, 0.f) & 0xffffu); ap[64] = (bf16_t)(cvt_pk_bf16(xi, 0.f) & 0xffffu);
            const float nr = lam.x * xr - lam.y * xi + er[j], ni = lam.x * xi + lam.y * xr + ei[j]; xr = nr; xi = ni; } }
}

__global__ void __launch_bounds__(512, 2) hymba_fwd(Args args) {
    extern __shared__ __attribute__((aligned(16))) unsigned char lds_raw[];
    LAS unsigned char* lds = (LAS unsigned char*)lds_raw;
    volatile LAS unsigned* MISC = (volatile LAS unsigned*)(lds + MISC_OFF);
    const int tid = threadIdx.x;
    const int G = gridDim.x; const int bx = blockIdx.x; const int vcu = (G % 8 == 0) ? (bx % 8) * (G / 8) + bx / 8 : bx;
    unsigned char* ws = args.ws;
    unsigned* ctl = (unsigned*)(ws + WS_CTL);
    for (int u = tid; u < (LDS_BYTES - MISC_OFF) / 4; u += 512) MISC[u] = 0u;
    __syncthreads();
    XcdBarrier bar; bar.bar = ctl + CW_BAR; bar.x = 0; bar.st = nullptr;
    if (MK_N_LAUNCHES == 1) bar = xcd_barrier_post(ctl + CW_BAR, MISC + 8);
    const int lo = args.ph_lo, hi = args.ph_hi;
#define IN(k) (lo <= (k) && (k) < hi)
#define SEAM(k) do { if (IN(k) && IN((k) + 1)) xcd_barrier(bar); } while (0)
    bf16_t* WIN = (bf16_t*)(ws + WS_WIN); bf16_t* WGLU = (bf16_t*)(ws + WS_WGLU); bf16_t* WOUT = (bf16_t*)(ws + WS_WOUT); bf16_t* WGU = (bf16_t*)(ws + WS_WGU); bf16_t* WD = (bf16_t*)(ws + WS_WD);
    bf16_t* WST = (bf16_t*)(ws + WS_WST); bf16_t* TW = (bf16_t*)(ws + WS_TW);
    bf16_t* XN = (bf16_t*)(ws + WS_XN); bf16_t* YG = (bf16_t*)(ws + WS_YG); bf16_t* XB = (bf16_t*)(ws + WS_XN);
    bf16_t* QKV = (bf16_t*)(ws + WS_BIG); bf16_t* A5 = (bf16_t*)(ws + WS_A5); float* E = (float*)(ws + WS_E); bf16_t* HB = (bf16_t*)(ws + WS_BIG);
    bf16_t* YAYS = (bf16_t*)(ws + WS_YAYS);
    float* ssqa16 = (float*)(ws + WS_SSQA16); float* ssqa = (float*)(ws + WS_SSQA); float* ssqs4 = (float*)(ws + WS_SSQS4); float* ssqx8 = (float*)(ws + WS_SSQX8);
    LAS float* XL = (LAS float*)(lds + RING_BYTES);

#define REP(k) _Pragma("unroll") for (int rep_ = (DUP_PHASE == (k)) ? 0 : 1; rep_ < 2; ++rep_)
#define ALPHA ((rep_ == 0 && args.dup >= 0) ? 0.0f : 1.0f)
    if (IN(0)) { REP(0) { p0_prologue(args, lds, vcu, G, tid); __syncthreads(); } SEAM(0); }
    if (IN(1)) {
        pg8::Gemm g{XN, WIN, DM, DM, DM, 0, 0}; pg8::StaticOrder S; S.init(M, INW, G, bx);
        pg8::EpiZ Ep{QKV, A5, args.in[I_QG], args.in[I_KG], XL, (const float*)(ws + WS_SSQ0)};
        REP(1) pg8::gemm_phase(lds, g, S, Ep);
        SEAM(1);
    }
    if (IN(2)) {
        for (int cidx = bx; cidx < 2 * SG; cidx += G) { const int g_ = cidx >> 1, pm_ = cidx & 1;
            { pg8::Gemm g{A5, WST, KS5, 512, 512, (size_t)RCH * KS5, (size_t)256 * 512}; pg8::ListOrder S; S.n = 1; S.u0.pm = pm_; S.u0.pn = 0; S.u0.g = g_; S.u0.kh = 0; S.u1 = S.u0;
              pg8::EpiE Ep{E};
              pg8::gemm_phase(lds, g, S, Ep); }
            asm volatile("s_waitcnt vmcnt(0)" ::: "memory"); __syncthreads();
            scan_chain(args, g_, pm_, tid);
            asm volatile("s_waitcnt vmcnt(0)" ::: "memory"); __syncthreads();
            { pg8::Gemm g{A5, TW, KS5, KS5, KS5, (size_t)RCH * KS5, (size_t)512 * KS5}; pg8::ListOrder S; S.n = 2; S.u0.pm = pm_; S.u0.pn = 0; S.u0.g = g_; S.u0.kh = 0; S.u1 = S.u0; S.u1.pn = 1;
              pg8::EpiS5Out Ep{YG};
              pg8::gemm_phase(lds, g, S, Ep); }
        }
        __syncthreads();
        attn_phase(args, lds, MISC, vcu, G, bx < 2 * SG ? 1 : 0, tid);
        SEAM(2);
    }
    if (IN(3)) {
        pg8::Gemm g{YG, WGLU, SW, SW, SW, 0, 0}; pg8::StaticOrder S; S.init(M, SW, G, bx);
        for (int t = vcu * 512 + tid; t < M; t += G * 512) { const f32x4* p = (const f32x4*)(ssqa16 + (size_t)t * 16); const f32x4 s0 = p[0], s1 = p[1], s2 = p[2], s3 = p[3];
            const f32x4 sv = (s0 + s1) + (s2 + s3); ssqa[t] = (sv[0] + sv[1]) + (sv[2] + sv[3]); }
        REP(3) { pg8::EpiGlu Ep{YG, args.in[I_BGLU], YAYS, ssqs4, XL}; pg8::gemm_phase(lds, g, S, Ep); }
        SEAM(3);
    }
    if (IN(4)) {
        pg8::Gemm g{YAYS, WOUT, DM, DM, AW, 0, 0}; pg8::SplitKOrder S; S.so.init(M, DM, G, bx);
        REP(4) { pg8::EpiRes1 Ep{XN, XB, ssqa, ssqs4, ssqx8, XL}; pg8::gemm_phase(lds, g, S, Ep); }
        SEAM(4);
    }
    if (IN(5)) {
        pg8::Gemm g{XB, WGU, DM, DM, DM, 0, 0}; pg8::StaticOrder S; S.init(M, 2 * DFF, G, bx);
        pg8::EpiSwiGLU Ep{HB, ssqx8};
        REP(5) pg8::gemm_phase(lds, g, S, Ep);
        SEAM(5);
    }
    if (IN(6)) {
        pg8::Gemm g{HB, WD, DFF, DFF, DFF, 0, 0}; pg8::StaticOrder S; S.init(M, DM, G, bx);
        REP(6) { pg8::EpiRes2 Ep{args.out, XB}; pg8::gemm_phase(lds, g, S, Ep); }
    }
#undef IN
#undef SEAM
}

extern "C" void kernel_launch(void* const* d_in, const int* in_sizes, int n_in, void* d_out, int out_size, void* d_ws, size_t ws_size, hipStream_t stream) {
    static int grid = 0;
    if (grid == 0) {
        if (n_in != 23 || in_sizes[0] != M * DM || out_size != M * DM || ws_size < WS_END) { fprintf(stderr, "kernel_launch: unexpected shapes (n_in %d, in0 %d, out %d, ws %zu < %zu)\n", n_in, n_in > 0 ? in_sizes[0] : -1, out_size, ws_size, (size_t)WS_END); grid = -1; return; }
        int dev = 0, cus = 0, per_cu = 0;
        if (hipGetDevice(&dev) != hipSuccess || hipDeviceGetAttribute(&cus, hipDeviceAttributeMultiprocessorCount, dev) != hipSuccess) { grid = -1; return; }
        if (hipFuncSetAttribute((const void*)hymba_fwd, hipFuncAttributeMaxDynamicSharedMemorySize, LDS_BYTES) != hipSuccess) { fprintf(stderr, "kernel_launch: hipFuncSetAttribute failed\n"); grid = -1; return; }
        if (hipOccupancyMaxActiveBlocksPerMultiprocessor(&per_cu, (const void*)hymba_fwd, 512, LDS_BYTES) != hipSuccess || per_cu < 1) { fprintf(stderr, "kernel_launch: occupancy query says %d blocks per CU\n", per_cu); (void)hipGetLastError(); per_cu = 1; }
        grid = cus;
    }
    if (grid < 0) return;
    (void)hipMemsetAsync((char*)d_ws + WS_CTL, 0, CTL_ZERO_BYTES, stream);
    Args a{}; a.dup = DUP_PHASE;
    for (int i = 0; i < 23; ++i) a.in[i] = (const float*)d_in[i];
    a.out = (float*)d_out; a.ws = (unsigned char*)d_ws;
    if (MK_N_LAUNCHES == 1) {
        a.ph_lo = 0; a.ph_hi = NPHASE; a.li = 0;
        hipLaunchKernelGGL(hymba_fwd, dim3(grid), dim3(512), LDS_BYTES, stream, a);
    } else {
        for (int li = 0; li < NPHASE; ++li) { a.ph_lo = li; a.ph_hi = li + 1; a.li = li; hipLaunchKernelGGL(hymba_fwd, dim3(grid), dim3(512), LDS_BYTES, stream, a); }
    }
}
```

Baseline: 1.448 ms.

## Use Toeplitz-structured S5 output weights, per-XCD barriers, and interleaved prologue work

The S5 output GEMM now stages its B operand from a compact Toeplitz kernel table plus a separate state-output table instead of a fully materialised weight matrix, which shrinks both the prologue table build and the B-side memory traffic. Grid barriers after the GLU, out-projection and SwiGLU phases are replaced with per-XCD group barriers when the grid has 256 workgroups. The prologue interleaves the S5 table construction with transposes and normalisation, and the ssqa reduction moves into the residual epilogue. GELU and sigmoid epilogues are vectorised in pairs, and SwiGLU caches the row norms across tiles that share a row block. The per-XCD barriers depend on every dependency staying within one XCD's tiles, which is a correctness risk.

```diff
diff --git a/kernel.hip b/kernel.hip
--- a/kernel.hip
+++ b/kernel.hip
@@ -27,9 +27,9 @@
 constexpr int NPHASE = 7;
 
 constexpr size_t MiB = 1u << 20;
-constexpr size_t WS_CTL = 0, CTL_ZERO_BYTES = 65536;
+constexpr size_t WS_CTL = 0, CTL_ZERO_BYTES = 262144;
 constexpr size_t WS_WIN = 1 * MiB, WS_WGLU = 17 * MiB, WS_WOUT = 19 * MiB, WS_WGU = 27 * MiB, WS_WD = 71 * MiB;
-constexpr size_t WS_WST = 93 * MiB, WS_TW = 109 * MiB, WS_LAML = 157 * MiB;
+constexpr size_t WS_WST = 93 * MiB, WS_KB = 109 * MiB, WS_WO = 111 * MiB, WS_LAML = 157 * MiB;
 constexpr size_t WS_XN = 158 * MiB;
 constexpr size_t WS_BIG = 222 * MiB;
 constexpr size_t WS_A5 = WS_BIG + 96 * MiB, WS_E = WS_BIG + 144 * MiB;
@@ -37,7 +37,8 @@
 constexpr size_t WS_SSQA16 = WS_SSQ, WS_SSQA = WS_SSQ + 1 * MiB, WS_SSQS4 = WS_SSQA + 65536, WS_SSQX8 = WS_SSQS4 + 4 * 65536, WS_SSQ0 = WS_SSQX8 + 8 * 65536;
 static_assert(WS_SSQ0 + 65536 <= WS_END, "ssq");
 constexpr int CW_BAR = 4096;
-static_assert((size_t)(CW_BAR + 3456) * 4 <= CTL_ZERO_BYTES, "ctl");
+constexpr int CW_GBAR = 8192;
+static_assert((size_t)(CW_GBAR + 8 * 3456) * 4 <= CTL_ZERO_BYTES, "ctl");
 
 constexpr int RING_BYTES = 131072;
 constexpr int MISC_OFF = 143360;
@@ -63,7 +64,7 @@
 __host__ __device__ __forceinline__ int perm32(int rho) { const int n = rho >> 4, i = rho & 15; return 8 * (i >> 2) + 4 * n + (i & 3); }
 
 struct Unit { int pm, pn, g, kh; };
-struct Gemm { const bf16_t* A; const bf16_t* Bt; int lda, ldb, K; size_t sA, sB; };
+struct Gemm { const bf16_t* A; const bf16_t* Bt; int lda, ldb, K; size_t sA, sB; const bf16_t* Bt2; };
 
 struct StaticOrder {
     int nM, nN, nwg, G, c;
@@ -97,10 +98,11 @@
     int tid = threadIdx.x; asm volatile("" : "+v"(tid));
     const int wid = __builtin_amdgcn_readfirstlane(tid >> 6), lane = tid & 63, wr = wid >> 2, wc = wid & 3, fr = lane & 15, fq = lane >> 4;
     const int K = g.K, nt = K / BK;
-    unsigned voffA[2], voffB[2];
+    unsigned voffA[2], voffB[2], voffT[2], voffS[2];
 #pragma unroll
     for (int i = 0; i < 2; ++i) { int R, C; stage_rc(tid * 16 + i * 8192, R, C); const int Rb = Epi::PERM ? ((R & ~31) + perm32(R & 31)) : R;
-        voffA[i] = (unsigned)(R * g.lda + C) * 2u; voffB[i] = (unsigned)(Rb * g.ldb + C) * 2u; }
+        voffA[i] = (unsigned)(R * g.lda + C) * 2u; voffB[i] = (unsigned)(Rb * g.ldb + C) * 2u;
+        voffT[i] = (unsigned)((((Rb >> 4) - (C >> 4) + 3) * 256 + (Rb & 15) * 16 + (C & 15)) * 2); voffS[i] = (unsigned)(Rb * 256 + C) * 2u; }
     const size_t kstep = (size_t)(BK * 2);
     const size_t hstepA = (size_t)HALF * g.lda * 2, hstepB = (size_t)HALF * g.ldb * 2;
     const unsigned ldsw = (unsigned)wid * 1024u;
@@ -131,27 +133,36 @@
     bf16x8 At[4][2], B0[2][2], B1[2][2];
     const char* cA = (const char*)g.A + ((size_t)cur.g * g.sA + (size_t)cur.pm * BM * g.lda + (size_t)cur.kh * K) * 2;
     const char* cB = (const char*)g.Bt + ((size_t)cur.g * g.sB + (size_t)cur.pn * BM * g.ldb + (size_t)cur.kh * K) * 2;
-    PG8_STAGE(PG8_SB(0, 0), cB, voffB); PG8_STAGE(PG8_SB(0, 1), cB + hstepB, voffB); PG8_STAGE(PG8_SA(0, 0), cA, voffA); PG8_STAGE(PG8_SA(0, 1), cA + hstepA, voffA);
+#define PG8_TBASE(u_) ((const char*)g.Bt + ((size_t)(u_).g * 64 * 256 + (size_t)(28 + 16 * (u_).pn) * 256) * 2)
+#define PG8_SBASE(u_) ((const char*)g.Bt2 + ((size_t)(u_).g * 512 * 256 + (size_t)(u_).pn * BM * 256) * 2)
+    const char* cT = PG8_TBASE(cur); const char* cS = PG8_SBASE(cur);
+#define PG8_STAGE_B(bufoff, ub_, ut_, us_, tile_, half_) do { \
+        if constexpr (Epi::TOEP) { const int tl_ = (tile_); const bool tz_ = tl_ < 8; \
+            const char* bp_ = tz_ ? (ut_) - (size_t)tl_ * 2048 + (size_t)(half_) * 4096 : (us_) + (size_t)(tl_ - 8) * 128 + (size_t)(half_) * (HALF * 256 * 2); \
+            unsigned vo_[2]; vo_[0] = tz_ ? voffT[0] : voffS[0]; vo_[1] = tz_ ? voffT[1] : voffS[1]; PG8_STAGE(bufoff, bp_, vo_); } \
+        else PG8_STAGE(bufoff, (ub_) + (size_t)(tile_) * kstep + (size_t)(half_) * hstepB, voffB); } while (0)
+    PG8_STAGE_B(PG8_SB(0, 0), cB, cT, cS, 0, 0); PG8_STAGE_B(PG8_SB(0, 1), cB, cT, cS, 0, 1); PG8_STAGE(PG8_SA(0, 0), cA, voffA); PG8_STAGE(PG8_SA(0, 1), cA + hstepA, voffA);
     if (wr == 1) PG8_BAR;
     PG8_WAIT_V(2); PG8_BAR;
-    PG8_STAGE(PG8_SB(1, 0), cB + kstep, voffB); PG8_STAGE(PG8_SA(1, 0), cA + kstep, voffA); PG8_STAGE(PG8_SB(1, 1), cB + hstepB + kstep, voffB);
+    PG8_STAGE_B(PG8_SB(1, 0), cB, cT, cS, 1, 0); PG8_STAGE(PG8_SA(1, 0), cA + kstep, voffA); PG8_STAGE_B(PG8_SB(1, 1), cB, cT, cS, 1, 1);
     PG8_WAIT_V(6); PG8_BAR;
     for (;;) {
         const bool has_next = S.next(ui + 1, nxt);
         const char* nA = has_next ? (const char*)g.A + ((size_t)nxt.g * g.sA + (size_t)nxt.pm * BM * g.lda + (size_t)nxt.kh * K) * 2 : cA;
         const char* nB = has_next ? (const char*)g.Bt + ((size_t)nxt.g * g.sB + (size_t)nxt.pn * BM * g.ldb + (size_t)nxt.kh * K) * 2 : cB;
+        const char* nT = has_next ? PG8_TBASE(nxt) : cT; const char* nS = has_next ? PG8_SBASE(nxt) : cS;
         for (int t = 0; t < nt; t += 2) {
             const bool last = (t == nt - 2);
             const char* a1 = cA + (size_t)(t + 1) * kstep;
-            const char* a2 = last ? nA : cA + (size_t)(t + 2) * kstep; const char* b2 = last ? nB : cB + (size_t)(t + 2) * kstep;
-            const char* a3 = a2 + kstep; const char* b3 = b2 + kstep;
+            const char* a2 = last ? nA : cA + (size_t)(t + 2) * kstep; const char* a3 = a2 + kstep;
+            const char* ub2 = last ? nB : cB; const char* ut2 = last ? nT : cT; const char* us2 = last ? nS : cS; const int ti2 = last ? 0 : t + 2;
             PG8_LDB(B0, 0, 0); PG8_LDB(B1, 0, 1); PG8_SCHED; PG8_LDA(At, 0, 0); PG8_STAGE(PG8_SA(1, 1), a1 + hstepA, voffA);
             PG8_WAIT_V(8); PG8_WAIT_L(0); PG8_BAR; PG8_MMA(0, 0, At, B0); PG8_MMA(0, 1, At, B1); PG8_BAR; PG8_SCHED;
-            PG8_LDA(At, 0, 1); PG8_STAGE(PG8_SB(0, 0), b2, voffB); PG8_STAGE(PG8_SB(0, 1), b2 + hstepB, voffB); PG8_STAGE(PG8_SA(0, 0), a2, voffA);
+            PG8_LDA(At, 0, 1); PG8_STAGE_B(PG8_SB(0, 0), ub2, ut2, us2, ti2, 0); PG8_STAGE_B(PG8_SB(0, 1), ub2, ut2, us2, ti2, 1); PG8_STAGE(PG8_SA(0, 0), a2, voffA);
             PG8_WAIT_V(8); PG8_WAIT_L(0); PG8_BAR; PG8_MMA(1, 0, At, B0); PG8_MMA(1, 1, At, B1); PG8_BAR; PG8_SCHED;
             PG8_LDB(B0, 1, 0); PG8_LDB(B1, 1, 1); PG8_SCHED; PG8_LDA(At, 1, 0); PG8_STAGE(PG8_SA(0, 1), a2 + hstepA, voffA);
             PG8_WAIT_V(8); PG8_WAIT_L(0); PG8_BAR; PG8_MMA(0, 0, At, B0); PG8_MMA(0, 1, At, B1); PG8_BAR; PG8_SCHED;
-            PG8_LDA(At, 1, 1); PG8_STAGE(PG8_SB(1, 0), b3, voffB); PG8_STAGE(PG8_SB(1, 1), b3 + hstepB, voffB); PG8_STAGE(PG8_SA(1, 0), a3, voffA);
+            PG8_LDA(At, 1, 1); PG8_STAGE_B(PG8_SB(1, 0), ub2, ut2, us2, ti2 + 1, 0); PG8_STAGE_B(PG8_SB(1, 1), ub2, ut2, us2, ti2 + 1, 1); PG8_STAGE(PG8_SA(1, 0), a3, voffA);
             PG8_WAIT_V(8); PG8_WAIT_L(0); PG8_BAR; PG8_MMA(1, 0, At, B0); PG8_MMA(1, 1, At, B1); PG8_BAR; PG8_SCHED;
         }
         if (wr == 0) PG8_BAR;
@@ -167,7 +178,7 @@
 #pragma unroll
                     for (int n = 0; n < 2; ++n) acc[a][b][m][n] = (f32x4){0.f, 0.f, 0.f, 0.f};
         }
-        cur = nxt; cA = nA; cB = nB; ++ui;
+        cur = nxt; cA = nA; cB = nB; cT = nT; cS = nS; ++ui;
         if (wr == 1) PG8_BAR;
     }
     PG8_WAIT_V(0);
@@ -175,6 +186,9 @@
 #undef PG8_SA
 #undef PG8_SB
 #undef PG8_STAGE
+#undef PG8_STAGE_B
+#undef PG8_TBASE
+#undef PG8_SBASE
 #undef PG8_LDA
 #undef PG8_LDB
 #undef PG8_MMA
@@ -187,7 +201,7 @@
 __device__ __forceinline__ u32x4 pack8(const f32x4 a, const f32x4 b) { u32x4 w; w.x = cvt_pk_bf16(a[0], a[1]); w.y = cvt_pk_bf16(a[2], a[3]); w.z = cvt_pk_bf16(b[0], b[1]); w.w = cvt_pk_bf16(b[2], b[3]); return w; }
 
 struct EpiZ {
-    static constexpr bool PERM = true, KSPLIT = false;
+    static constexpr bool PERM = true, KSPLIT = false, TOEP = false;
     bf16_t* QKV; bf16_t* A5; const float* qg; const float* kg; LAS float* X; const float* ssq0;
     __device__ __forceinline__ void operator()(f32x4 (&acc)[2][2][4][2], const Unit& u, int wr, int wc, int fr, int fq) const {
         float rs0[2][4];
@@ -229,7 +243,7 @@
     }
 };
 struct EpiE {
-    static constexpr bool PERM = false, KSPLIT = false;
+    static constexpr bool PERM = false, KSPLIT = false, TOEP = false;
     float* E;
     __device__ __forceinline__ void operator()(f32x4 (&acc)[2][2][4][2], const Unit& u, int wr, int wc, int fr, int fq) const {
 #pragma unroll
@@ -243,7 +257,7 @@
     }
 };
 struct EpiS5Out {
-    static constexpr bool PERM = true, KSPLIT = false;
+    static constexpr bool PERM = true, KSPLIT = false, TOEP = true;
     bf16_t* Yg;
     __device__ __forceinline__ void operator()(f32x4 (&acc)[2][2][4][2], const Unit& u, int wr, int wc, int fr, int fq) const {
 #pragma unroll
@@ -252,14 +266,19 @@
             for (int m = 0; m < 4; ++m) { const int R = u.pm * BM + ai * HALF + wr * 64 + m * 16 + fr;
 #pragma unroll
                 for (int bj = 0; bj < 2; ++bj) { const int n8 = u.pn * BM + bj * HALF + wc * 32 + 8 * fq, s = n8 >> 4, c0 = n8 & 15;
-                    f32x4 v0 = acc[ai][bj][m][0], v1 = acc[ai][bj][m][1];
-#pragma unroll
-                    for (int e = 0; e < 4; ++e) { v0[e] = gelu_tanh(v0[e]); v1[e] = gelu_tanh(v1[e]); }
-                    *(u32x4*)(Yg + (size_t)(R * CL + s) * SW + u.g * SC + c0) = pack8(v0, v1); } }
+                    f32x4 vv[2];
+#pragma unroll
+                    for (int n = 0; n < 2; ++n)
+#pragma unroll
+                        for (int hf = 0; hf < 2; ++hf) { const f32x2 xv = (f32x2){acc[ai][bj][m][n][2 * hf], acc[ai][bj][m][n][2 * hf + 1]};
+                            const f32x2 t = (xv * -2.30220818f) * ((xv * xv) * 0.044715f + 1.0f); f32x2 ev; ev.x = fast_exp2(t.x); ev.y = fast_exp2(t.y);
+                            const f32x2 dv = ev + 1.0f; f32x2 rv; rv.x = fast_rcp(dv.x); rv.y = fast_rcp(dv.y);
+                            const f32x2 yv = xv * rv; vv[n][2 * hf] = yv.x; vv[n][2 * hf + 1] = yv.y; }
+                    *(u32x4*)(Yg + (size_t)(R * CL + s) * SW + u.g * SC + c0) = pack8(vv[0], vv[1]); } }
     }
 };
 struct EpiGlu {
-    static constexpr bool PERM = true, KSPLIT = false;
+    static constexpr bool PERM = true, KSPLIT = false, TOEP = false;
     const bf16_t* Yg; const float* bias; bf16_t* YAYS; float* ssq4; LAS float* X;
     __device__ __forceinline__ void operator()(f32x4 (&acc)[2][2][4][2], const Unit& u, int wr, int wc, int fr, int fq) const {
         const int c8b = u.pn * BM + wc * 32 + 8 * fq;
@@ -281,8 +300,13 @@
                 for (int bj = 0; bj < 2; ++bj) { const int c8 = c8b + bj * HALF; const u32x4 y = yv[m][bj];
                     const f32x4 a0 = acc[ai][bj][m][0] + bv[bj][0], a1 = acc[ai][bj][m][1] + bv[bj][1];
                     f32x4 v0, v1;
-                    v0[0] = bf_lo(y.x) * sigmoidf_(a0[0]); v0[1] = bf_hi(y.x) * sigmoidf_(a0[1]); v0[2] = bf_lo(y.y) * sigmoidf_(a0[2]); v0[3] = bf_hi(y.y) * sigmoidf_(a0[3]);
-                    v1[0] = bf_lo(y.z) * sigmoidf_(a1[0]); v1[1] = bf_hi(y.z) * sigmoidf_(a1[1]); v1[2] = bf_lo(y.w) * sigmoidf_(a1[2]); v1[3] = bf_hi(y.w) * sigmoidf_(a1[3]);
+                    { const unsigned yw[4] = {y.x, y.y, y.z, y.w};
+#pragma unroll
+                      for (int hf = 0; hf < 4; ++hf) { const f32x2 av = hf < 2 ? (f32x2){a0[2 * hf], a0[2 * hf + 1]} : (f32x2){a1[2 * hf - 4], a1[2 * hf - 3]};
+                          const f32x2 t = av * -1.44269504089f; f32x2 ev; ev.x = fast_exp2(t.x); ev.y = fast_exp2(t.y);
+                          const f32x2 dv = ev + 1.0f; f32x2 rv; rv.x = fast_rcp(dv.x); rv.y = fast_rcp(dv.y);
+                          const f32x2 yv = (f32x2){bf_lo(yw[hf]), bf_hi(yw[hf])} * rv;
+                          if (hf < 2) { v0[2 * hf] = yv.x; v0[2 * hf + 1] = yv.y; } else { v1[2 * hf - 4] = yv.x; v1[2 * hf - 3] = yv.y; } } }
 #pragma unroll
                     for (int e = 0; e < 4; ++e) ss += v0[e] * v0[e] + v1[e] * v1[e];
                     *(u32x4*)(YAYS + (size_t)row * DM + AW + c8) = pack8(v0, v1); }
@@ -299,8 +323,8 @@
     }
 };
 struct EpiRes1 {
-    static constexpr bool PERM = true, KSPLIT = true;
-    const bf16_t* xb; bf16_t* XB; const float* ssqa; const float* ssqs4; float* ssqx8; LAS float* X;
+    static constexpr bool PERM = true, KSPLIT = true, TOEP = false;
+    const bf16_t* xb; bf16_t* XB; const float* ssqa16; const float* ssqs4; float* ssqx8; LAS float* X;
     __device__ __forceinline__ void operator()(f32x4 (&acc)[2][2][4][2], const Unit& u, int wr, int wc, int fr, int fq) const {
         if (u.kh == 0) {
 #pragma unroll
@@ -308,7 +332,8 @@
 #pragma unroll
             for (int m = 0; m < 4; ++m) { const int row = u.pm * BM + ai * HALF + wr * 64 + m * 16 + fr;
                 const float sq = (ssqs4[row] + ssqs4[M + row]) + (ssqs4[2 * M + row] + ssqs4[3 * M + row]);
-                const float ra = __builtin_amdgcn_rsqf(ssqa[row] * (1.0f / AW) + RMS_EPS), rs = __builtin_amdgcn_rsqf(sq * (1.0f / SW) + RMS_EPS), f = ra * fast_rcp(rs);
+                const f32x4* pa = (const f32x4*)(ssqa16 + (size_t)row * 16); const f32x4 sa4 = (pa[0] + pa[1]) + (pa[2] + pa[3]); const float sa = (sa4[0] + sa4[1]) + (sa4[2] + sa4[3]);
+                const float ra = __builtin_amdgcn_rsqf(sa * (1.0f / AW) + RMS_EPS), rs = __builtin_amdgcn_rsqf(sq * (1.0f / SW) + RMS_EPS), f = ra * fast_rcp(rs);
 #pragma unroll
                 for (int bj = 0; bj < 2; ++bj)
 #pragma unroll
@@ -349,17 +374,17 @@
     }
 };
 struct EpiSwiGLU {
-    static constexpr bool PERM = true, KSPLIT = false;
-    bf16_t* H; const float* ssqx8;
+    static constexpr bool PERM = true, KSPLIT = false, TOEP = false;
+    bf16_t* H; const float* ssqx8; mutable float rsv[2][4]; mutable int cpm;
     __device__ __forceinline__ void operator()(f32x4 (&acc)[2][2][4][2], const Unit& u, int wr, int wc, int fr, int fq) const {
-        float rsv[2][4];
+        if (u.pm != cpm) { cpm = u.pm;
 #pragma unroll
         for (int ai = 0; ai < 2; ++ai)
 #pragma unroll
             for (int m = 0; m < 4; ++m) { const int row = u.pm * BM + ai * HALF + wr * 64 + m * 16 + fr; float sq = 0.f;
 #pragma unroll
                 for (int t = 0; t < 8; ++t) sq += ssqx8[(size_t)t * M + row];
-                rsv[ai][m] = __builtin_amdgcn_rsqf(sq * (1.0f / DM) + RMS_EPS); }
+                rsv[ai][m] = __builtin_amdgcn_rsqf(sq * (1.0f / DM) + RMS_EPS); } }
 #pragma unroll
         for (int ai = 0; ai < 2; ++ai)
 #pragma unroll
@@ -376,7 +401,7 @@
     }
 };
 struct EpiRes2 {
-    static constexpr bool PERM = true, KSPLIT = false;
+    static constexpr bool PERM = true, KSPLIT = false, TOEP = false;
     float* out; const bf16_t* XB;
     __device__ __forceinline__ void operator()(f32x4 (&acc)[2][2][4][2], const Unit& u, int wr, int wc, int fr, int fq) const {
 #pragma unroll
@@ -411,14 +436,13 @@
 __device__ __forceinline__ unsigned xb_xcc_id() { return (unsigned)__builtin_amdgcn_s_getreg((3 << 11) | 20) & 0xFu; }
 #define XB_SPIN(cond, bar) do { unsigned _sp = 0; while (cond) { __builtin_amdgcn_s_sleep(1); \
     if ((++_sp & 255u) == 0u) { if (xb_ld(&(bar)[XB_TMO])) break; if (_sp > XB_SPIN_CAP) { atomicAdd(&(bar)[XB_TMO], 1u); break; } } } } while (0)
-struct XcdBarrier { unsigned* bar; unsigned x; volatile LAS unsigned* st; };
-__device__ __forceinline__ XcdBarrier xcd_barrier_post(unsigned* bar, volatile LAS unsigned* st) {
-    XcdBarrier b; b.bar = bar; b.x = xb_xcc_id(); b.st = st;
+struct XcdBarrier { unsigned* bar; unsigned x; volatile LAS unsigned* st; unsigned nwg; };
+__device__ __forceinline__ XcdBarrier xcd_barrier_post(unsigned* bar, volatile LAS unsigned* st, unsigned nwg) {
+    XcdBarrier b; b.bar = bar; b.x = xb_xcc_id(); b.st = st; b.nwg = nwg;
     if (threadIdx.x == 0) (void)xb_add(&bar[XB_XCNT(b.x)], 1u);
     return b;
 }
-__device__ __forceinline__ void xcd_barrier_complete(unsigned* bar, unsigned x, unsigned& nloc, unsigned& nx) {
-    const unsigned G = gridDim.x * gridDim.y * gridDim.z;
+__device__ __forceinline__ void xcd_barrier_complete(unsigned* bar, unsigned x, unsigned& nloc, unsigned& nx, unsigned G) {
     unsigned sum, cnt, mine, sp = 0u;
     for (;;) {
         sum = 0u; cnt = 0u; mine = 0u;
@@ -437,7 +461,7 @@
         unsigned* bar = b.bar;
         __builtin_amdgcn_s_waitcnt(0);
         unsigned nloc = b.st[0], nx = b.st[1];
-        if (nloc == 0u) { xcd_barrier_complete(bar, b.x, nloc, nx); b.st[0] = nloc; b.st[1] = nx; }
+        if (nloc == 0u) { xcd_barrier_complete(bar, b.x, nloc, nx, b.nwg); b.st[0] = nloc; b.st[1] = nx; }
         const unsigned old = xb_add(&bar[XB_XSUB(b.x)], 1u);
         const unsigned gen = old / nloc;
         if (old + 1u == (gen + 1u) * nloc) {
@@ -568,24 +592,18 @@
           u32x4 w0, w1; w0.x = cvt_pk_bf16(v[0], v[1]); w0.y = cvt_pk_bf16(v[2], v[3]); w0.z = cvt_pk_bf16(v[4], v[5]); w0.w = cvt_pk_bf16(v[6], v[7]);
           w1.x = cvt_pk_bf16(v[8], v[9]); w1.y = cvt_pk_bf16(v[10], v[11]); w1.z = cvt_pk_bf16(v[12], v[13]); w1.w = cvt_pk_bf16(v[14], v[15]);
           *(u32x4*)(dst + sp * 16) = w0; *(u32x4*)(dst + sp * 16 + 8) = w1; } }
+    { const int L = 16 * q + (tid >> 5), c = (tid >> 1) & 15, c0 = (tid & 1) * 8;
+      if (L < 63) { const float dsv = dsk[g * SC + c]; float v[8];
+          const LAS float* k0 = Kt + ((L >= 31 ? (L - 31) : (32 + 31 - L)) * 16 + c) * 16 + c0;
+#pragma unroll
+          for (int e = 0; e < 8; ++e) v[e] = k0[e];
+          if (L == 31) { const LAS float* k1 = Kt + (32 * 16 + c) * 16 + c0;
+#pragma unroll
+              for (int e = 0; e < 8; ++e) v[e] += k1[e] + ((c == c0 + e) ? dsv : 0.f); }
+          u32x4 w; w.x = cvt_pk_bf16(v[0], v[1]); w.y = cvt_pk_bf16(v[2], v[3]); w.z = cvt_pk_bf16(v[4], v[5]); w.w = cvt_pk_bf16(v[6], v[7]);
+          *(u32x4*)((bf16_t*)(ws + WS_KB) + (((size_t)g * 64 + L) * 16 + c) * 16 + c0) = w; } }
     { const int c = tid & 15, s = 8 * q + ((tid >> 4) & 7), hi2 = tid >> 7;
-      bf16_t* dst = (bf16_t*)(ws + WS_TW) + ((size_t)g * 512 + s * 16 + c) * KS5;
-      const float dsv = dsk[g * SC + c];
-#pragma unroll 1
-      for (int it = 0; it < 8; ++it) { const int sp = hi2 + 4 * it; f32x4 v[4];
-          const LAS f32x4* k0 = (const LAS f32x4*)(Kt + ((sp <= s ? (s - sp) : (32 + sp - s)) * 16 + c) * 16);
-#pragma unroll
-          for (int e = 0; e < 4; ++e) v[e] = k0[e];
-          if (sp == s) { const LAS f32x4* k1 = (const LAS f32x4*)(Kt + (32 * 16 + c) * 16);
-#pragma unroll
-              for (int e = 0; e < 4; ++e) v[e] += k1[e];
-#pragma unroll
-              for (int e = 0; e < 4; ++e)
-#pragma unroll
-                  for (int k = 0; k < 4; ++k) v[e][k] += (c == 4 * e + k) ? dsv : 0.f; }
-          u32x4 w0, w1; w0.x = cvt_pk_bf16(v[0][0], v[0][1]); w0.y = cvt_pk_bf16(v[0][2], v[0][3]); w0.z = cvt_pk_bf16(v[1][0], v[1][1]); w0.w = cvt_pk_bf16(v[1][2], v[1][3]);
-          w1.x = cvt_pk_bf16(v[2][0], v[2][1]); w1.y = cvt_pk_bf16(v[2][2], v[2][3]); w1.z = cvt_pk_bf16(v[3][0], v[3][1]); w1.w = cvt_pk_bf16(v[3][2], v[3][3]);
-          *(u32x4*)(dst + sp * 16) = w0; *(u32x4*)(dst + sp * 16 + 8) = w1; }
+      bf16_t* dst = (bf16_t*)(ws + WS_WO) + ((size_t)g * 512 + s * 16 + c) * 256;
       { const int d = hi2 >> 1, ri = hi2 & 1, pw = d == 0 ? (s + 1) : (CL - s);
 #pragma unroll 1
         for (int pb = 0; pb < 8; ++pb) { float v[8];
@@ -593,7 +611,7 @@
             for (int e = 0; e < 8; ++e) { const int p = 8 * pb + e; const f32x2 cm = Cm[(d * 64 + p) * 16 + c], lp = LP[(d * 64 + p) * 33 + pw];
                 v[e] = ri == 0 ? (cm.x * lp.x - cm.y * lp.y) : -(cm.x * lp.y + cm.y * lp.x); }
             u32x4 w; w.x = cvt_pk_bf16(v[0], v[1]); w.y = cvt_pk_bf16(v[2], v[3]); w.z = cvt_pk_bf16(v[4], v[5]); w.w = cvt_pk_bf16(v[6], v[7]);
-            *(u32x4*)(dst + 512 + hi2 * 64 + 8 * pb) = w; } } }
+            *(u32x4*)(dst + hi2 * 64 + 8 * pb) = w; } } }
     __syncthreads();
 }
 
@@ -602,22 +620,24 @@
     const int wave = __builtin_amdgcn_readfirstlane(tid >> 6), lane = tid & 63;
     unsigned char* ws = a.ws;
     S5Params P5; p0_s5_params(a, (vcu < SG * 4 ? vcu : SG * 4 - 1) >> 2, tid, P5);
-    if (vcu & 1) { for (int it = vcu; it < SG * 4; it += G) { if (it != vcu) p0_s5_params(a, it >> 2, tid, P5); p0_s5_tables(a, lds, it >> 2, it & 3, tid, P5); } }
     const int gw = vcu * 8 + wave, NGW = G * 8;
     constexpr int I_IN = (DM / 64) * (INW / 64), I_GL = (SW / 64) * (SW / 64), I_OUT = (DM / 64) * (DM / 64), I_GU = (DM / 64) * (DFF / 64), I_DN = (DFF / 64) * (DM / 64);
     constexpr int NITEMS = I_IN + I_GL + I_OUT + 2 * I_GU + I_DN;
-    for (int it = gw; it < NITEMS; it += NGW) {
-        int r = it;
-        if (r < I_IN) { const int nb = INW / 64, kb = r / nb, n0 = (r % nb) * 64; p0_transpose_item(a.in[I_WIN], INW, a.in[I_GMIX], (bf16_t*)(ws + WS_WIN), DM, n0, kb * 64, n0, lane); continue; } r -= I_IN;
-        if (r < I_GL) { const int nb = SW / 64, kb = r / nb, n0 = (r % nb) * 64; p0_transpose_item(a.in[I_WGLU], SW, nullptr, (bf16_t*)(ws + WS_WGLU), SW, n0, kb * 64, n0, lane); continue; } r -= I_GL;
-        if (r < I_OUT) { const int nb = DM / 64, kb = r / nb, n0 = (r % nb) * 64, k0 = kb * 64;
-            p0_transpose_item(a.in[I_WOUT], DM, k0 < AW ? a.in[I_GOA] : a.in[I_GOS] - AW, (bf16_t*)(ws + WS_WOUT), DM, n0, k0, n0, lane); continue; } r -= I_OUT;
-        if (r < 2 * I_GU) { const int up = r >= I_GU; if (up) r -= I_GU; const int nb = DFF / 64, kb = r / nb, n0 = (r % nb) * 64;
-            p0_transpose_item(up ? a.in[I_WU] : a.in[I_WG], DFF, a.in[I_GFFN], (bf16_t*)(ws + WS_WGU), DM, 256 * (n0 >> 7) + (n0 & 127) + (up ? 128 : 0), kb * 64, n0, lane); continue; } r -= 2 * I_GU;
-        { const int nb = DM / 64, kb = r / nb, n0 = (r % nb) * 64; p0_transpose_item(a.in[I_WD], DM, nullptr, (bf16_t*)(ws + WS_WD), DFF, n0, kb * 64, n0, lane); }
-    }
     const float* x = a.in[I_X]; bf16_t* XN = (bf16_t*)(ws + WS_XN); float* ssq0 = (float*)(ws + WS_SSQ0);
-    for (int m = gw; m < M; m += 2 * NGW) { const int m1 = m + NGW < M ? m + NGW : m;
+    const int n_tr = (NITEMS + NGW - 1) / NGW, n_xn = (M + 2 * NGW - 1) / (2 * NGW), n_steps = n_tr + n_xn, tstep = vcu % n_steps;
+    for (int st = 0; st < n_steps; ++st) {
+        if (st == tstep) { for (int it = vcu; it < SG * 4; it += G) { if (it != vcu) p0_s5_params(a, it >> 2, tid, P5); p0_s5_tables(a, lds, it >> 2, it & 3, tid, P5); } }
+        if (st < n_tr) {
+            int r = gw + st * NGW; if (r >= NITEMS) continue;
+            if (r < I_IN) { const int nb = INW / 64, kb = r / nb, n0 = (r % nb) * 64; p0_transpose_item(a.in[I_WIN], INW, a.in[I_GMIX], (bf16_t*)(ws + WS_WIN), DM, n0, kb * 64, n0, lane); continue; } r -= I_IN;
+            if (r < I_GL) { const int nb = SW / 64, kb = r / nb, n0 = (r % nb) * 64; p0_transpose_item(a.in[I_WGLU], SW, nullptr, (bf16_t*)(ws + WS_WGLU), SW, n0, kb * 64, n0, lane); continue; } r -= I_GL;
+            if (r < I_OUT) { const int nb = DM / 64, kb = r / nb, n0 = (r % nb) * 64, k0 = kb * 64;
+                p0_transpose_item(a.in[I_WOUT], DM, k0 < AW ? a.in[I_GOA] : a.in[I_GOS] - AW, (bf16_t*)(ws + WS_WOUT), DM, n0, k0, n0, lane); continue; } r -= I_OUT;
+            if (r < 2 * I_GU) { const int up = r >= I_GU; if (up) r -= I_GU; const int nb = DFF / 64, kb = r / nb, n0 = (r % nb) * 64;
+                p0_transpose_item(up ? a.in[I_WU] : a.in[I_WG], DFF, a.in[I_GFFN], (bf16_t*)(ws + WS_WGU), DM, 256 * (n0 >> 7) + (n0 & 127) + (up ? 128 : 0), kb * 64, n0, lane); continue; } r -= 2 * I_GU;
+            { const int nb = DM / 64, kb = r / nb, n0 = (r % nb) * 64; p0_transpose_item(a.in[I_WD], DM, nullptr, (bf16_t*)(ws + WS_WD), DFF, n0, kb * 64, n0, lane); }
+            continue; }
+        { const int m = gw + (st - n_tr) * 2 * NGW; if (m >= M) continue; const int m1 = m + NGW < M ? m + NGW : m;
         const f32x4* xr0 = (const f32x4*)(x + (size_t)m * DM) + lane; const f32x4* xr1 = (const f32x4*)(x + (size_t)m1 * DM) + lane; f32x4 v0[8], v1[8]; float s0 = 0.f, s1 = 0.f;
 #pragma unroll
         for (int j = 0; j < 8; ++j) { v0[j] = __builtin_nontemporal_load(xr0 + 64 * j); v1[j] = __builtin_nontemporal_load(xr1 + 64 * j); }
@@ -627,9 +647,8 @@
             u32x2 w; w.x = cvt_pk_bf16(v0[j][0], v0[j][1]); w.y = cvt_pk_bf16(v0[j][2], v0[j][3]); o0[64 * j] = w;
             u32x2 w2; w2.x = cvt_pk_bf16(v1[j][0], v1[j][1]); w2.y = cvt_pk_bf16(v1[j][2], v1[j][3]); o1[64 * j] = w2; }
         s0 = wave_sum(s0); s1 = wave_sum(s1);
-        if (lane == 0) { ssq0[m] = s0; ssq0[m1] = s1; }
-    }
-    if (!(vcu & 1)) { for (int it = vcu; it < SG * 4; it += G) { if (it != vcu) p0_s5_params(a, it >> 2, tid, P5); p0_s5_tables(a, lds, it >> 2, it & 3, tid, P5); } }
+        if (lane == 0) { ssq0[m] = s0; ssq0[m1] = s1; } }
+    }
 }
 
 constexpr int ATT_PF = 6;
@@ -770,37 +789,40 @@
     unsigned* ctl = (unsigned*)(ws + WS_CTL);
     for (int u = tid; u < (LDS_BYTES - MISC_OFF) / 4; u += 512) MISC[u] = 0u;
     __syncthreads();
-    XcdBarrier bar; bar.bar = ctl + CW_BAR; bar.x = 0; bar.st = nullptr;
-    if (MK_N_LAUNCHES == 1) bar = xcd_barrier_post(ctl + CW_BAR, MISC + 8);
+    XcdBarrier bar; bar.bar = ctl + CW_BAR; bar.x = 0; bar.st = nullptr; bar.nwg = (unsigned)G;
+    XcdBarrier gbar = bar;
+    const bool grp_ok = (G == 256);
+    if (MK_N_LAUNCHES == 1) { bar = xcd_barrier_post(ctl + CW_BAR, MISC + 8, (unsigned)G); if (grp_ok) gbar = xcd_barrier_post(ctl + CW_GBAR + (bx & 7) * XCD_BAR_WORDS, MISC + 10, (unsigned)(G / 8)); else gbar = bar; }
     const int lo = args.ph_lo, hi = args.ph_hi;
 #define IN(k) (lo <= (k) && (k) < hi)
 #define SEAM(k) do { if (IN(k) && IN((k) + 1)) xcd_barrier(bar); } while (0)
+#define SEAM_G(k) do { if (IN(k) && IN((k) + 1)) xcd_barrier(gbar); } while (0)
     bf16_t* WIN = (bf16_t*)(ws + WS_WIN); bf16_t* WGLU = (bf16_t*)(ws + WS_WGLU); bf16_t* WOUT = (bf16_t*)(ws + WS_WOUT); bf16_t* WGU = (bf16_t*)(ws + WS_WGU); bf16_t* WD = (bf16_t*)(ws + WS_WD);
-    bf16_t* WST = (bf16_t*)(ws + WS_WST); bf16_t* TW = (bf16_t*)(ws + WS_TW);
+    bf16_t* WST = (bf16_t*)(ws + WS_WST); bf16_t* KBT = (bf16_t*)(ws + WS_KB); bf16_t* WOT = (bf16_t*)(ws + WS_WO);
     bf16_t* XN = (bf16_t*)(ws + WS_XN); bf16_t* YG = (bf16_t*)(ws + WS_YG); bf16_t* XB = (bf16_t*)(ws + WS_XN);
     bf16_t* QKV = (bf16_t*)(ws + WS_BIG); bf16_t* A5 = (bf16_t*)(ws + WS_A5); float* E = (float*)(ws + WS_E); bf16_t* HB = (bf16_t*)(ws + WS_BIG);
     bf16_t* YAYS = (bf16_t*)(ws + WS_YAYS);
-    float* ssqa16 = (float*)(ws + WS_SSQA16); float* ssqa = (float*)(ws + WS_SSQA); float* ssqs4 = (float*)(ws + WS_SSQS4); float* ssqx8 = (float*)(ws + WS_SSQX8);
+    float* ssqa16 = (float*)(ws + WS_SSQA16); float* ssqs4 = (float*)(ws + WS_SSQS4); float* ssqx8 = (float*)(ws + WS_SSQX8);
     LAS float* XL = (LAS float*)(lds + RING_BYTES);
 
 #define REP(k) _Pragma("unroll") for (int rep_ = (DUP_PHASE == (k)) ? 0 : 1; rep_ < 2; ++rep_)
 #define ALPHA ((rep_ == 0 && args.dup >= 0) ? 0.0f : 1.0f)
     if (IN(0)) { REP(0) { p0_prologue(args, lds, vcu, G, tid); __syncthreads(); } SEAM(0); }
     if (IN(1)) {
-        pg8::Gemm g{XN, WIN, DM, DM, DM, 0, 0}; pg8::StaticOrder S; S.init(M, INW, G, bx);
+        pg8::Gemm g{XN, WIN, DM, DM, DM, 0, 0, nullptr}; pg8::StaticOrder S; S.init(M, INW, G, bx);
         pg8::EpiZ Ep{QKV, A5, args.in[I_QG], args.in[I_KG], XL, (const float*)(ws + WS_SSQ0)};
         REP(1) pg8::gemm_phase(lds, g, S, Ep);
         SEAM(1);
     }
     if (IN(2)) {
         for (int cidx = bx; cidx < 2 * SG; cidx += G) { const int g_ = cidx >> 1, pm_ = cidx & 1;
-            { pg8::Gemm g{A5, WST, KS5, 512, 512, (size_t)RCH * KS5, (size_t)256 * 512}; pg8::ListOrder S; S.n = 1; S.u0.pm = pm_; S.u0.pn = 0; S.u0.g = g_; S.u0.kh = 0; S.u1 = S.u0;
+            { pg8::Gemm g{A5, WST, KS5, 512, 512, (size_t)RCH * KS5, (size_t)256 * 512, nullptr}; pg8::ListOrder S; S.n = 1; S.u0.pm = pm_; S.u0.pn = 0; S.u0.g = g_; S.u0.kh = 0; S.u1 = S.u0;
               pg8::EpiE Ep{E};
               pg8::gemm_phase(lds, g, S, Ep); }
             asm volatile("s_waitcnt vmcnt(0)" ::: "memory"); __syncthreads();
             scan_chain(args, g_, pm_, tid);
             asm volatile("s_waitcnt vmcnt(0)" ::: "memory"); __syncthreads();
-            { pg8::Gemm g{A5, TW, KS5, KS5, KS5, (size_t)RCH * KS5, (size_t)512 * KS5}; pg8::ListOrder S; S.n = 2; S.u0.pm = pm_; S.u0.pn = 0; S.u0.g = g_; S.u0.kh = 0; S.u1 = S.u0; S.u1.pn = 1;
+            { pg8::Gemm g{A5, KBT, KS5, KS5, KS5, (size_t)RCH * KS5, 0, WOT}; pg8::ListOrder S; S.n = 2; S.u0.pm = pm_; S.u0.pn = 0; S.u0.g = g_; S.u0.kh = 0; S.u1 = S.u0; S.u1.pn = 1;
               pg8::EpiS5Out Ep{YG};
               pg8::gemm_phase(lds, g, S, Ep); }
         }
@@ -809,25 +831,23 @@
         SEAM(2);
     }
     if (IN(3)) {
-        pg8::Gemm g{YG, WGLU, SW, SW, SW, 0, 0}; pg8::StaticOrder S; S.init(M, SW, G, bx);
-        for (int t = vcu * 512 + tid; t < M; t += G * 512) { const f32x4* p = (const f32x4*)(ssqa16 + (size_t)t * 16); const f32x4 s0 = p[0], s1 = p[1], s2 = p[2], s3 = p[3];
-            const f32x4 sv = (s0 + s1) + (s2 + s3); ssqa[t] = (sv[0] + sv[1]) + (sv[2] + sv[3]); }
+        pg8::Gemm g{YG, WGLU, SW, SW, SW, 0, 0, nullptr}; pg8::StaticOrder S; S.init(M, SW, G, bx);
         REP(3) { pg8::EpiGlu Ep{YG, args.in[I_BGLU], YAYS, ssqs4, XL}; pg8::gemm_phase(lds, g, S, Ep); }
-        SEAM(3);
+        SEAM_G(3);
     }
     if (IN(4)) {
-        pg8::Gemm g{YAYS, WOUT, DM, DM, AW, 0, 0}; pg8::SplitKOrder S; S.so.init(M, DM, G, bx);
-        REP(4) { pg8::EpiRes1 Ep{XN, XB, ssqa, ssqs4, ssqx8, XL}; pg8::gemm_phase(lds, g, S, Ep); }
-        SEAM(4);
+        pg8::Gemm g{YAYS, WOUT, DM, DM, AW, 0, 0, nullptr}; pg8::SplitKOrder S; S.so.init(M, DM, G, bx);
+        REP(4) { pg8::EpiRes1 Ep{XN, XB, ssqa16, ssqs4, ssqx8, XL}; pg8::gemm_phase(lds, g, S, Ep); }
+        SEAM_G(4);
     }
     if (IN(5)) {
-        pg8::Gemm g{XB, WGU, DM, DM, DM, 0, 0}; pg8::StaticOrder S; S.init(M, 2 * DFF, G, bx);
-        pg8::EpiSwiGLU Ep{HB, ssqx8};
+        pg8::Gemm g{XB, WGU, DM, DM, DM, 0, 0, nullptr}; pg8::StaticOrder S; S.init(M, 2 * DFF, G, bx);
+        pg8::EpiSwiGLU Ep{HB, ssqx8, {{0.f, 0.f, 0.f, 0.f}, {0.f, 0.f, 0.f, 0.f}}, -1};
         REP(5) pg8::gemm_phase(lds, g, S, Ep);
-        SEAM(5);
+        SEAM_G(5);
     }
     if (IN(6)) {
-        pg8::Gemm g{HB, WD, DFF, DFF, DFF, 0, 0}; pg8::StaticOrder S; S.init(M, DM, G, bx);
+        pg8::Gemm g{HB, WD, DFF, DFF, DFF, 0, 0, nullptr}; pg8::StaticOrder S; S.init(M, DM, G, bx);
         REP(6) { pg8::EpiRes2 Ep{args.out, XB}; pg8::gemm_phase(lds, g, S, Ep); }
     }
 #undef IN
```

After: 1.410 ms. 2.6% less time.
